# Optimization experiments

Measured on AMD Instinct MI355X. Metric: run time of the kernel, lower is better.

## Reference

```python
"""One inference step of a hybrid diffusion / flow-matching backbone (2 trunk layers).

Every layer applies two sandwich-normalised, adaLN-modulated sub-layers:
  1. a parallel token-mixing sub-layer. One combined input projection of the modulated
     RMSNorm output is split into the columns of three branches:
       A: windowed grouped-query attention (+-128 tokens, 8 q heads / 2 kv heads, learned
          per-head sink logit, 2-D axial rotary on latent tokens, banded 128-token blocks);
       B: 2-D neighbourhood attention over the 64-wide token grid (min(8,ROWS) x 16
          clamped window, keys/values gathered per query row, learned per-head 2-D
          relative-position bias);
       C: FNet-style Fourier mixing (real part of the 2-D DFT over positions x channels)
          on 4 channel groups of 128 channels.
     Each branch is projected to D_MODEL, the branches are merged with per-channel sigmoid
     gates computed from the same normalised input (also columns of the combined
     projection), then one output projection.
  2. a dense SwiGLU FFN.
Context tokens are an un-noised prefix run through the SAME weights, modulated by c_ctx,
and read only context tokens. Latent queries of A and B attend in one softmax to their
latent keys plus all cached context keys. Fourier mixing treats context and latent as
separate sequences.

Inputs:
  x_prompt  (BATCH, SEQ, D_MODEL)          context tokens of new requests (group i)
  x_sample  (DEC_BATCH, DEC_SEQ, D_MODEL)  noisy latent tokens (group ii)
  cache_a_k, cache_a_v (DEC_BATCH, DEPTH, PAST_LEN, A_KV_HEADS, HEAD_DIM)
  cache_b_k, cache_b_v (DEC_BATCH, DEPTH, PAST_LEN, B_HEADS, HEAD_DIM)
  c (DEC_BATCH, D_MODEL) conditioning, c_ctx (D_MODEL,) learned context modulation vector
  weights stacked with a leading DEPTH axis.
Output tuple:
  (y_prompt  (BATCH, SEQ, D_MODEL),
   y_sample  (DEC_BATCH, DEC_SEQ, D_MODEL),
   new_a_k   (BATCH, DEPTH, SEQ, A_KV_HEADS, HEAD_DIM),
   new_a_v   (BATCH, DEPTH, SEQ, A_KV_HEADS, HEAD_DIM),
   new_b_k   (BATCH, DEPTH, SEQ, B_HEADS, HEAD_DIM),
   new_b_v   (BATCH, DEPTH, SEQ, B_HEADS, HEAD_DIM))
"""
import jax, jax.numpy as jnp
from jax import lax
import numpy as np

D_MODEL = 1024
BATCH = 16
SEQ = 256
DEPTH = 2
DEC_BATCH = 4
DEC_SEQ = 1024
PAST_LEN = 256

GRID_W = 64
HEAD_DIM = 64
BRANCH_DIM = D_MODEL // 2
A_Q_HEADS = BRANCH_DIM // HEAD_DIM
A_KV_HEADS = A_Q_HEADS // 4
A_GROUP = A_Q_HEADS // A_KV_HEADS
A_WINDOW = 128
A_BLOCK = 128
B_HEADS = BRANCH_DIM // HEAD_DIM
B_WIN_ROWS = 8
B_WIN_COLS = 16
C_GROUPS = 4
C_GROUP_DIM = BRANCH_DIM // C_GROUPS
N_BRANCH = 3
D_FF = -(-8 * D_MODEL // (3 * 256)) * 256
ROPE_BASE = 10000.0
NORM_EPS = 1e-6
NEG_INF = -1e30
IN_SIZES = (A_Q_HEADS * HEAD_DIM, A_KV_HEADS * HEAD_DIM, A_KV_HEADS * HEAD_DIM,
            B_HEADS * HEAD_DIM, B_HEADS * HEAD_DIM, B_HEADS * HEAD_DIM,
            BRANCH_DIM, N_BRANCH * D_MODEL)
IN_SPLITS = tuple(int(s) for s in np.cumsum(IN_SIZES)[:-1])
D_IN = int(sum(IN_SIZES))


def rms_norm(x, g):
    xf = x.astype(jnp.float32)
    y = xf * lax.rsqrt(jnp.mean(xf * xf, axis=-1, keepdims=True) + NORM_EPS)
    return (y * g.astype(jnp.float32)).astype(x.dtype)


def axial_rope(n_tokens):
    t = jnp.arange(n_tokens, dtype=jnp.int32)
    row = (t // GRID_W).astype(jnp.float32)
    col = (t % GRID_W).astype(jnp.float32)
    n_pairs_axis = HEAD_DIM // 4
    inv = ROPE_BASE ** (-jnp.arange(n_pairs_axis, dtype=jnp.float32) / n_pairs_axis)
    ang = jnp.concatenate([row[:, None] * inv, col[:, None] * inv], axis=-1)
    return jnp.cos(ang), jnp.sin(ang)


def apply_rope(x, cos, sin):
    half = HEAD_DIM // 2
    xf = x.astype(jnp.float32)
    x1, x2 = xf[..., :half], xf[..., half:]
    c = cos[None, :, None, :]
    s = sin[None, :, None, :]
    return jnp.concatenate([x1 * c - x2 * s, x1 * s + x2 * c], axis=-1).astype(x.dtype)


def sink_softmax(s, sink):
    m = jnp.maximum(jnp.max(s, axis=-1, keepdims=True), sink)
    e = jnp.exp(s - m)
    return e / (jnp.sum(e, axis=-1, keepdims=True) + jnp.exp(sink - m))


def combined_projection(h, w_in):
    B, T, _ = h.shape
    qa, ka, va, qb, kb, vb, uc, gates = jnp.split(h @ w_in, IN_SPLITS, axis=-1)
    heads = lambda z, n: z.reshape(B, T, n, HEAD_DIM)
    return (heads(qa, A_Q_HEADS), heads(ka, A_KV_HEADS), heads(va, A_KV_HEADS),
            heads(qb, B_HEADS), heads(kb, B_HEADS), heads(vb, B_HEADS), uc, gates)


def gqa_sink_context(q, k, v, sink):
    B, S = q.shape[:2]
    qg = q.reshape(B, S, A_KV_HEADS, A_GROUP, HEAD_DIM)
    s = jnp.einsum('bqkgd,bskd->bkgqs', qg, k, preferred_element_type=jnp.float32) * HEAD_DIM ** -0.5
    p = sink_softmax(s, sink.astype(jnp.float32).reshape(1, A_KV_HEADS, A_GROUP, 1, 1))
    o = jnp.einsum('bkgqs,bskd->bqkgd', p.astype(v.dtype), v)
    return o.reshape(B, S, A_Q_HEADS * HEAD_DIM)


def window_gqa_latent(q, k, v, ck, cv, sink):
    B, T = q.shape[:2]
    nb = T // A_BLOCK
    qb = q.reshape(B, nb, A_BLOCK, A_KV_HEADS, A_GROUP, HEAD_DIM)
    pad = ((0, 0), (A_BLOCK, A_BLOCK), (0, 0), (0, 0))
    kp = jnp.pad(k, pad)
    vp = jnp.pad(v, pad)
    idx = np.arange(nb)[:, None] * A_BLOCK + np.arange(3 * A_BLOCK)[None, :]
    kb = kp[:, idx]
    vb = vp[:, idx]
    qpos = np.arange(T).reshape(nb, A_BLOCK)
    kpos = idx - A_BLOCK
    valid = ((np.abs(qpos[:, :, None] - kpos[:, None, :]) <= A_WINDOW)
             & (kpos >= 0)[:, None, :] & (kpos < T)[:, None, :])
    scale = HEAD_DIM ** -0.5
    s_band = jnp.einsum('bnqkgd,bnskd->bnkgqs', qb, kb, preferred_element_type=jnp.float32) * scale
    s_band = jnp.where(valid[None, :, None, None], s_band, NEG_INF)
    s_ctx = jnp.einsum('bnqkgd,bpkd->bnkgqp', qb, ck, preferred_element_type=jnp.float32) * scale
    p = sink_softmax(jnp.concatenate([s_band, s_ctx], axis=-1),
                     sink.astype(jnp.float32).reshape(1, 1, A_KV_HEADS, A_GROUP, 1, 1))
    n_band = 3 * A_BLOCK
    o = (jnp.einsum('bnkgqs,bnskd->bnqkgd', p[..., :n_band].astype(v.dtype), vb)
         + jnp.einsum('bnkgqp,bpkd->bnqkgd', p[..., n_band:].astype(cv.dtype), cv))
    return o.reshape(B, T, A_Q_HEADS * HEAD_DIM)


def mha_context(q, k, v):
    B, S = q.shape[:2]
    s = jnp.einsum('bqhd,bshd->bhqs', q, k, preferred_element_type=jnp.float32) * HEAD_DIM ** -0.5
    p = jax.nn.softmax(s, axis=-1)
    o = jnp.einsum('bhqs,bshd->bqhd', p.astype(v.dtype), v)
    return o.reshape(B, S, B_HEADS * HEAD_DIM)


def neighbourhood_latent(q, k, v, ck, cv, rpb):
    B, T, H, D = q.shape
    rows = T // GRID_W
    kr = min(B_WIN_ROWS, rows)
    kc = B_WIN_COLS
    reg = 2 * kc
    ncb = GRID_W // kc
    cols = np.arange(GRID_W)
    win_start = np.clip(cols - kc // 2, 0, GRID_W - kc)
    reg_cols = np.clip(np.arange(ncb) * kc - kc // 2, 0, GRID_W - reg)[:, None] + np.arange(reg)
    q_cols = cols.reshape(ncb, kc)
    ws = win_start[q_cols][:, :, None]
    col_ok = (reg_cols[:, None, :] >= ws) & (reg_cols[:, None, :] < ws + kc)
    dc_idx = np.clip(reg_cols[:, None, :] - q_cols[:, :, None] + B_WIN_COLS - 1, 0, 2 * B_WIN_COLS - 2)
    scale = HEAD_DIM ** -0.5
    qg = q.reshape(B, rows, GRID_W, H, D)
    kg = k.reshape(B, rows, GRID_W, H, D)
    vg = v.reshape(B, rows, GRID_W, H, D)
    n_loc = kr * reg

    def row_block(r):
        r0 = jnp.clip(r - kr // 2, 0, rows - kr)
        k_reg = lax.dynamic_slice_in_dim(kg, r0, kr, axis=1)[:, :, reg_cols]
        v_reg = lax.dynamic_slice_in_dim(vg, r0, kr, axis=1)[:, :, reg_cols]
        q_blk = lax.dynamic_index_in_dim(qg, r, axis=1, keepdims=False).reshape(B, ncb, kc, H, D)
        s_loc = jnp.einsum('bnqhd,bmnshd->bhnqms', q_blk, k_reg, preferred_element_type=jnp.float32) * scale
        row_idx = (r0 + jnp.arange(kr) - r + B_WIN_ROWS - 1)[None, None, :, None]
        bias = rpb[:, row_idx, dc_idx[:, :, None, :]].astype(jnp.float32)
        s_loc = jnp.where(col_ok[None, None, :, :, None, :], s_loc + bias[None], NEG_INF)
        s_loc = s_loc.reshape(B, H, ncb, kc, n_loc)
        s_ctx = jnp.einsum('bnqhd,bphd->bhnqp', q_blk, ck, preferred_element_type=jnp.float32) * scale
        p = jax.nn.softmax(jnp.concatenate([s_loc, s_ctx], axis=-1), axis=-1)
        p_loc = p[..., :n_loc].reshape(B, H, ncb, kc, kr, reg).astype(v.dtype)
        o = (jnp.einsum('bhnqms,bmnshd->bnqhd', p_loc, v_reg)
             + jnp.einsum('bhnqp,bphd->bnqhd', p[..., n_loc:].astype(cv.dtype), cv))
        return o.reshape(B, GRID_W, H * D)

    o = lax.map(row_block, jnp.arange(rows))
    return jnp.moveaxis(o, 0, 1).reshape(B, T, H * D)


def fourier_mix(u):
    B, T, _ = u.shape
    ug = u.reshape(B, T, C_GROUPS, C_GROUP_DIM).astype(jnp.float32)
    f = jnp.fft.fft2(ug, axes=(1, 3), norm='ortho').real
    return f.reshape(B, T, BRANCH_DIM).astype(u.dtype)


def merge_branches(oa, ob, oc, gates, w_branch, w_out):
    ga, gb, gc = jnp.split(gates, N_BRANCH, axis=-1)
    m = (jax.nn.sigmoid(ga) * (oa @ w_branch[0]) + jax.nn.sigmoid(gb) * (ob @ w_branch[1])
         + jax.nn.sigmoid(gc) * (oc @ w_branch[2]))
    return m @ w_out


def swiglu(h, w_ffn_in, w_ffn_out):
    g, u = jnp.split(h @ w_ffn_in, 2, axis=-1)
    return (jax.nn.silu(g) * u) @ w_ffn_out


def trunk_layer(x, mod, g_pre, g_post, w_in_l, w_branch_l, w_out_l, w_ffn_in_l, w_ffn_out_l, attend):
    sh1, sc1, g1, sh2, sc2, g2 = jnp.split(mod, 6, axis=-1)
    h = rms_norm(x, g_pre[0]) * (1 + sc1) + sh1
    qa, ka, va, qb, kb, vb, uc, gates = combined_projection(h, w_in_l)
    oa, ob = attend(qa, ka, va, qb, kb, vb)
    oc = fourier_mix(uc)
    y = merge_branches(oa, ob, oc, gates, w_branch_l, w_out_l)
    x = x + g1 * rms_norm(y, g_post[0])
    h = rms_norm(x, g_pre[1]) * (1 + sc2) + sh2
    x = x + g2 * rms_norm(swiglu(h, w_ffn_in_l, w_ffn_out_l), g_post[1])
    return x, (ka, va, kb, vb)


def setup_inputs(seed: int = 0) -> dict:
    key = jax.random.key(seed)
    ks = jax.random.split(key, 19)
    f32 = jnp.float32
    nrm = lambda k, shape, s: jax.random.normal(k, shape, f32) * s
    return {
        "x_prompt": nrm(ks[0], (BATCH, SEQ, D_MODEL), 1.0),
        "x_sample": nrm(ks[1], (DEC_BATCH, DEC_SEQ, D_MODEL), 1.0),
        "cache_a_k": nrm(ks[2], (DEC_BATCH, DEPTH, PAST_LEN, A_KV_HEADS, HEAD_DIM), 1.0),
        "cache_a_v": nrm(ks[3], (DEC_BATCH, DEPTH, PAST_LEN, A_KV_HEADS, HEAD_DIM), 1.0),
        "cache_b_k": nrm(ks[4], (DEC_BATCH, DEPTH, PAST_LEN, B_HEADS, HEAD_DIM), 1.0),
        "cache_b_v": nrm(ks[5], (DEC_BATCH, DEPTH, PAST_LEN, B_HEADS, HEAD_DIM), 1.0),
        "c": nrm(ks[6], (DEC_BATCH, D_MODEL), 1.0),
        "c_ctx": nrm(ks[7], (D_MODEL,), 1.0),
        "w_ada": nrm(ks[8], (DEPTH, D_MODEL, 6 * D_MODEL), 0.5 * D_MODEL ** -0.5),
        "b_ada": nrm(ks[9], (DEPTH, 6 * D_MODEL), 0.02),
        "norm_pre": 1.0 + nrm(ks[10], (DEPTH, 2, D_MODEL), 0.02),
        "norm_post": 1.0 + nrm(ks[11], (DEPTH, 2, D_MODEL), 0.02),
        "w_in": nrm(ks[12], (DEPTH, D_MODEL, D_IN), D_MODEL ** -0.5),
        "a_sink": nrm(ks[13], (DEPTH, A_Q_HEADS), 1.0),
        "b_rpb": nrm(ks[14], (DEPTH, B_HEADS, 2 * B_WIN_ROWS - 1, 2 * B_WIN_COLS - 1), 0.1),
        "w_branch": nrm(ks[15], (DEPTH, N_BRANCH, BRANCH_DIM, D_MODEL), BRANCH_DIM ** -0.5),
        "w_out": nrm(ks[16], (DEPTH, D_MODEL, D_MODEL), D_MODEL ** -0.5),
        "w_ffn_in": nrm(ks[17], (DEPTH, D_MODEL, 2 * D_FF), D_MODEL ** -0.5),
        "w_ffn_out": nrm(ks[18], (DEPTH, D_FF, D_MODEL), D_FF ** -0.5),
    }


def reference(x_prompt, x_sample, cache_a_k, cache_a_v, cache_b_k, cache_b_v, c, c_ctx,
              w_ada, b_ada, norm_pre, norm_post, w_in, a_sink, b_rpb, w_branch, w_out,
              w_ffn_in, w_ffn_out):
    x = x_prompt
    ak, av, bk, bv = [], [], [], []
    for l in range(DEPTH):
        mod = jax.nn.silu(c_ctx) @ w_ada[l] + b_ada[l]
        x, (ka, va, kb, vb) = trunk_layer(
            x, mod, norm_pre[l], norm_post[l], w_in[l], w_branch[l], w_out[l], w_ffn_in[l], w_ffn_out[l],
            lambda qa, ka, va, qb, kb, vb: (gqa_sink_context(qa, ka, va, a_sink[l]), mha_context(qb, kb, vb)))
        ak.append(ka)
        av.append(va)
        bk.append(kb)
        bv.append(vb)
    y_prompt = x
    new_a_k = jnp.stack(ak, axis=1)
    new_a_v = jnp.stack(av, axis=1)
    new_b_k = jnp.stack(bk, axis=1)
    new_b_v = jnp.stack(bv, axis=1)

    cos, sin = axial_rope(x_sample.shape[1])
    x = x_sample
    for l in range(DEPTH):
        mod = (jax.nn.silu(c) @ w_ada[l] + b_ada[l])[:, None, :]
        x, _ = trunk_layer(
            x, mod, norm_pre[l], norm_post[l], w_in[l], w_branch[l], w_out[l], w_ffn_in[l], w_ffn_out[l],
            lambda qa, ka, va, qb, kb, vb: (
                window_gqa_latent(apply_rope(qa, cos, sin), apply_rope(ka, cos, sin), va,
                                  cache_a_k[:, l], cache_a_v[:, l], a_sink[l]),
                neighbourhood_latent(qb, kb, vb, cache_b_k[:, l], cache_b_v[:, l], b_rpb[l])))
    y_sample = x
    return (y_prompt, y_sample, new_a_k, new_a_v, new_b_k, new_b_v)
```

## Files before the change

### kernel.hip

```cpp
#include <hip/hip_runtime.h>
#include <cstdio>
#include <cstdint>

#ifndef MK_PER_PHASE
#define MK_PER_PHASE 0
#endif

#ifndef DIS
#define DIS 0
#endif
#ifndef PROBE_PH
#define PROBE_PH -1
#define PROBE_REP 1
#endif
#ifndef PROBE_HI
#define PROBE_HI PROBE_PH
#endif
#ifndef FUSED_ROWS
#define FUSED_ROWS 1
#endif
#ifndef PROBE_EPI
#define PROBE_EPI 0
#endif
#ifndef PROBE_BAR
#define PROBE_BAR 0
#endif
#ifndef PROBE_TWICE
#define PROBE_TWICE 0
#endif
#ifndef PREREAD
#define PREREAD 0
#endif
#ifndef PROBE_SKIP
#define PROBE_SKIP 0
#endif
#define LAS __attribute__((address_space(3)))
#define GAS __attribute__((address_space(1)))
typedef unsigned short bf16_t;
typedef short bf16x8 __attribute__((ext_vector_type(8)));
typedef short s16x4 __attribute__((ext_vector_type(4)));
typedef float f32x4 __attribute__((ext_vector_type(4)));
typedef float f32x2 __attribute__((ext_vector_type(2)));
typedef float f32x16 __attribute__((ext_vector_type(16)));
typedef unsigned u32x4 __attribute__((ext_vector_type(4)));
typedef unsigned u32x2 __attribute__((ext_vector_type(2)));
typedef __bf16 bf16x2_t __attribute__((ext_vector_type(2)));

constexpr int DM = 1024, NTOK = 8192, NCTX = 4096, DEPTH = 2, DIN = 5888, DFF = 2816, DFF2 = 5632;
constexpr int OUT_NAK = 8388608, OUT_NAV = 9437184, OUT_NBK = 10485760, OUT_NBV = 14680064, OUT_TOTAL = 18874368;
constexpr float LOG2E = 1.4426950408889634f;
constexpr float QSCALE = 0.125f * LOG2E;
constexpr float NORM_EPS = 1e-6f;
constexpr float NEGBIG = -1e30f, MINIT = -1e20f;

constexpr size_t MiB = 1u << 20;
constexpr size_t WS_CTL = 0, CTL_ZERO_BYTES = 64 * 1024;
constexpr size_t WS_MOD = 1 * MiB;
constexpr size_t WS_ROPEC = 1 * MiB + 256 * 1024;
constexpr size_t WS_ROPES = 1 * MiB + 384 * 1024;
constexpr size_t WS_DFTC = 2 * MiB;
constexpr size_t WS_CKA = 3 * MiB, WS_CVAT = 3 * MiB + 512 * 1024;
constexpr size_t WS_CKB = 4 * MiB, WS_CVBT = 6 * MiB;
constexpr size_t WS_DFTL = 8 * MiB;
constexpr size_t WS_W = 12 * MiB, W_LAYER = 34 * MiB;
constexpr size_t W_IN = 0, W_BR = 11 * MiB + 512 * 1024, W_OUT = W_BR + 4 * MiB, W_F1 = W_OUT + 2 * MiB, W_F2 = W_F1 + 11 * MiB;
constexpr size_t WS_H = 80 * MiB;
constexpr size_t WS_QA = 96 * MiB, WS_KA = 104 * MiB, WS_VAT = 106 * MiB, WS_QB = 108 * MiB, WS_KB = 116 * MiB, WS_VBT = 124 * MiB, WS_UT = 132 * MiB;
constexpr size_t WS_MB = 96 * MiB;
constexpr size_t WS_G = 140 * MiB;
constexpr size_t WS_AB = 140 * MiB;
constexpr size_t WS_OC = 188 * MiB;
constexpr size_t WS_Y = 188 * MiB;
constexpr size_t WS_END = 220 * MiB;
static_assert(W_F2 + 5 * MiB + 512 * 1024 == W_LAYER, "weight map");
constexpr size_t WS_XS = 1 * MiB + 512 * 1024;
constexpr int CW_XCNT = 8192;
constexpr int CW_MODCNT = 512;
constexpr int CW_BAR = 1024;

constexpr int RING_BYTES = 147456;
constexpr int LDSCTL_OFF = RING_BYTES, MISC_OFF = LDSCTL_OFF + 320;
constexpr int TW_OFF = RING_BYTES + 1024;
constexpr int EXCH_OFF = 155648;
constexpr int LDS_BYTES = 163840;
constexpr int NWAVES = 8;

__device__ __forceinline__ unsigned f2bf(float f) { unsigned u = __builtin_bit_cast(unsigned, f); return (u + 0x7fffu + ((u >> 16) & 1u)) >> 16; }
__device__ __forceinline__ unsigned pk2(float lo, float hi) { f32x2 v = {lo, hi}; bf16x2_t b = __builtin_convertvector(v, bf16x2_t); return __builtin_bit_cast(unsigned, b); }
__device__ __forceinline__ u32x2 pk4(f32x4 v) { u32x2 r; r.x = pk2(v[0], v[1]); r.y = pk2(v[2], v[3]); return r; }
__device__ __forceinline__ void st8(void* p, u32x2 v) { *(u32x2*)p = v; }
__device__ __forceinline__ void st16f(float* p, f32x4 v) { *(f32x4*)p = v; }
__device__ __forceinline__ void st16u(void* p, u32x4 v) { *(u32x4*)p = v; }
__device__ __forceinline__ void st2(bf16_t* p, unsigned v) { *p = (bf16_t)v; }
__device__ __forceinline__ float bf2f(unsigned short b) { return __builtin_bit_cast(float, (unsigned)b << 16); }
__device__ __forceinline__ f32x4 ld_bf4(const bf16_t* p) { const u32x2 w = *(const u32x2*)p; f32x4 r; r[0] = __builtin_bit_cast(float, w.x << 16); r[1] = __builtin_bit_cast(float, w.x & 0xffff0000u);
    r[2] = __builtin_bit_cast(float, w.y << 16); r[3] = __builtin_bit_cast(float, w.y & 0xffff0000u); return r; }
__device__ __forceinline__ float shx(float v, int o, int lane) { return __builtin_bit_cast(float, __builtin_amdgcn_ds_bpermute((lane ^ o) << 2, __builtin_bit_cast(int, v))); }
__device__ __forceinline__ float wave_sum(float v, int lane) {
#pragma unroll
    for (int o = 1; o < 64; o <<= 1) v += shx(v, o, lane);
    return v;
}
__device__ __forceinline__ float fast_rcp(float x) { return __builtin_amdgcn_rcpf(x); }
__device__ __forceinline__ float sigmoidf_(float x) { x = fminf(fmaxf(x, -30.f), 30.f); return fast_rcp(1.f + __builtin_amdgcn_exp2f(-x * LOG2E)); }

__device__ __forceinline__ int opaque_tid() { int t = threadIdx.x; asm volatile("" : "+v"(t)); return t; }
namespace pg8 {
constexpr int BM = 256, BK = 64, HALF = 128, HTB = HALF * BK * 2, STAGE_BYTES = 8 * HTB, NXCD = 8, WGM = 8;
__host__ __device__ __forceinline__ int lds_byte(int r, int c) { const int st = (r >> 4) * 2 + (c >> 5), rr = r & 15, cc = c & 31, ob = rr * 64 + cc * 2; return st * 1024 + (ob ^ (((ob >> 9) & 1) << 5)); }
__host__ __device__ __forceinline__ void stage_rc(int b, int& R, int& C) { const int st = b / 1024, sb = b % 1024, swz = sb ^ (((sb >> 9) & 1) << 5); R = (st >> 1) * 16 + swz / 64; C = (st & 1) * 32 + (swz % 64) / 2; }

struct Unit { int pm, pn, tag; unsigned A, B; };
struct Dims { int K, lda, ldb; };

__device__ __forceinline__ void tile_of(int L, int nM, int nN, int& pm, int& pn) {
    const int nwg = nM * nN; int wgid = L;
    { const int q = nwg / NXCD, r = nwg % NXCD, xcd = wgid % NXCD, off = wgid / NXCD; wgid = (xcd < r ? xcd * (q + 1) : r * (q + 1) + (xcd - r) * q) + off; }
    const int nig = WGM * nN, gid = wgid / nig, fm = gid * WGM, gsz = (nM - fm) < WGM ? (nM - fm) : WGM;
    pm = fm + ((wgid % nig) % gsz); pn = (wgid % nig) / gsz;
}
__device__ __forceinline__ bool tile_local(int i, int c, int mpx, int nN, int& pm, int& pn) {
    const int L = i * 32 + (c & 31); if (L >= mpx * nN) return false;
    pm = (c >> 5) * mpx + (L & (mpx - 1)); pn = L / mpx; return true; }
struct GridSched {
    unsigned A, B; int nM, nN, G, c; unsigned tA, tB; int lm;
    __device__ __forceinline__ bool next(int i, Unit& u) const {
        if (lm) { if (!tile_local(i, c, nM >> 3, nN, u.pm, u.pn)) return false; }
        else { const int L = i * G + c; if (L >= nM * nN) return false; tile_of(L, nM, nN, u.pm, u.pn); }
        u.tag = 0; u.A = A + (unsigned)u.pm * tA; u.B = B + (unsigned)u.pn * tB; return true;
    }
};

template <class Epi, class Sched>
__device__ __forceinline__ void gemm_phase(LAS unsigned char* lds, const unsigned char* wsb, const Dims g, const Sched& S, const Epi& E) {
    const int tid = opaque_tid(), wid = __builtin_amdgcn_readfirstlane(tid >> 6), lane = tid & 63, wr = wid >> 2, wc = wid & 3, fr = lane & 15, fq = lane >> 4;
    int K = g.K, lda_ = g.lda, ldb_ = g.ldb;
    asm volatile("" : "+s"(K), "+s"(lda_), "+s"(ldb_));
    const int nt = K / BK;
    unsigned voffA, voffB;
    { int R, C; stage_rc(tid * 16, R, C); voffA = (unsigned)(R * lda_ + C) * 2u; voffB = (unsigned)(R * ldb_ + C) * 2u; }
    const unsigned qvoffA = 64u * lda_ * 2u, qvoffB = 64u * ldb_ * 2u;
    constexpr unsigned kstep = BK * 2;
    constexpr int aux_voffA = 0, aux_voffB = 0;
    const unsigned hstepA = (unsigned)HALF * lda_ * 2u, hstepB = (unsigned)HALF * ldb_ * 2u;
    const unsigned ldsw = (unsigned)wid * 1024u;
    const int aoff = lds_byte(wr * 64 + fr, fq * 8), boff = lds_byte(wc * 32 + fr, fq * 8);
#define PG8_SA(b, h) (((b) * 2 + (h)) * HTB)
#define PG8_SB(b, h) ((4 + (b) * 2 + (h)) * HTB)
#define PG8_STAGE(bufoff, gbase, voff) do { _Pragma("unroll") for (int _i = 0; _i < 2; ++_i) \
        __builtin_amdgcn_global_load_lds((const unsigned*)((const char*)wsb + (size_t)((gbase) + _i * q##voff) + (voff)), (LAS unsigned*)(lds + (bufoff) + ldsw + _i * 8192), 16, 0, aux_##voff); } while (0)
#define PG8_LDA(dst, b, h) do { _Pragma("unroll") for (int m = 0; m < 4; ++m) _Pragma("unroll") for (int k = 0; k < 2; ++k) dst[m][k] = *(const LAS bf16x8*)(lds + PG8_SA(b, h) + aoff + m * 2048 + k * 1024); } while (0)
#define PG8_LDB(dst, b, h) do { _Pragma("unroll") for (int n = 0; n < 2; ++n) _Pragma("unroll") for (int k = 0; k < 2; ++k) dst[n][k] = *(const LAS bf16x8*)(lds + PG8_SB(b, h) + boff + n * 2048 + k * 1024); } while (0)
#define PG8_MMA(ai, bj, At, Bt) do { __builtin_amdgcn_s_setprio(1); _Pragma("unroll") for (int m = 0; m < 4; ++m) _Pragma("unroll") for (int n = 0; n < 2; ++n) _Pragma("unroll") for (int k = 0; k < 2; ++k) \
        acc[ai][bj][m][n] = __builtin_amdgcn_mfma_f32_16x16x32_bf16(Bt[n][k], At[m][k], acc[ai][bj][m][n], 0, 0, 0); __builtin_amdgcn_s_setprio(0); } while (0)
#define PG8_WAIT_V(n) asm volatile("s_waitcnt vmcnt(" #n ")" ::: "memory")
#define PG8_WAIT_L(n) asm volatile("s_waitcnt lgkmcnt(" #n ")" ::: "memory")
#define PG8_BAR __builtin_amdgcn_s_barrier()
#define PG8_SCHED __builtin_amdgcn_sched_barrier(0)
    Unit cur, nxt; int ui = 0;
    if (!S.next(0, cur)) return;
    f32x4 acc[2][2][4][2];
#pragma unroll
    for (int a = 0; a < 2; ++a)
#pragma unroll
        for (int b = 0; b < 2; ++b)
#pragma unroll
            for (int m = 0; m < 4; ++m)
#pragma unroll
                for (int n = 0; n < 2; ++n) acc[a][b][m][n] = (f32x4){0.f, 0.f, 0.f, 0.f};
    bf16x8 At[4][2], B0[2][2], B1[2][2];
    unsigned cA = cur.A, cB = cur.B;
    PG8_STAGE(PG8_SB(0, 0), cB, voffB); PG8_STAGE(PG8_SB(0, 1), cB + hstepB, voffB); PG8_STAGE(PG8_SA(0, 0), cA, voffA); PG8_STAGE(PG8_SA(0, 1), cA + hstepA, voffA);
    if (wr == 1) PG8_BAR;
    PG8_WAIT_V(2); PG8_BAR;
    PG8_STAGE(PG8_SB(1, 0), cB + kstep, voffB); PG8_STAGE(PG8_SA(1, 0), cA + kstep, voffA); PG8_STAGE(PG8_SB(1, 1), cB + hstepB + kstep, voffB);
    PG8_WAIT_V(6); PG8_BAR;
    for (;;) {
        const bool has_next = S.next(ui + 1, nxt);
        const unsigned nA = has_next ? nxt.A : cA, nB = has_next ? nxt.B : cB;
        for (int t = 0; t < nt; t += 2) {
            const bool last = (t == nt - 2);
            const unsigned a1 = cA + (unsigned)(t + 1) * kstep;
            const unsigned a2 = last ? nA : cA + (unsigned)(t + 2) * kstep, b2 = last ? nB : cB + (unsigned)(t + 2) * kstep;
            const unsigned a3 = a2 + kstep, b3 = b2 + kstep;
            PG8_LDB(B0, 0, 0); PG8_LDB(B1, 0, 1); PG8_SCHED; PG8_LDA(At, 0, 0); PG8_STAGE(PG8_SA(1, 1), a1 + hstepA, voffA);
            PG8_WAIT_V(8); PG8_WAIT_L(0); PG8_BAR; PG8_MMA(0, 0, At, B0); PG8_MMA(0, 1, At, B1); PG8_BAR; PG8_SCHED;
            PG8_LDA(At, 0, 1); PG8_STAGE(PG8_SB(0, 0), b2, voffB); PG8_STAGE(PG8_SB(0, 1), b2 + hstepB, voffB); PG8_STAGE(PG8_SA(0, 0), a2, voffA);
            PG8_WAIT_V(8); PG8_WAIT_L(0); PG8_BAR; PG8_MMA(1, 0, At, B0); PG8_MMA(1, 1, At, B1); PG8_BAR; PG8_SCHED;
            PG8_LDB(B0, 1, 0); PG8_LDB(B1, 1, 1); PG8_SCHED; PG8_LDA(At, 1, 0); PG8_STAGE(PG8_SA(0, 1), a2 + hstepA, voffA);
            PG8_WAIT_V(8); PG8_WAIT_L(0); PG8_BAR; PG8_MMA(0, 0, At, B0); PG8_MMA(0, 1, At, B1); PG8_BAR; PG8_SCHED;
            PG8_LDA(At, 1, 1); PG8_STAGE(PG8_SB(1, 0), b3, voffB); PG8_STAGE(PG8_SB(1, 1), b3 + hstepB, voffB); PG8_STAGE(PG8_SA(1, 0), a3, voffA);
            PG8_WAIT_V(8); PG8_WAIT_L(0); PG8_BAR; PG8_MMA(1, 0, At, B0); PG8_MMA(1, 1, At, B1); PG8_BAR; PG8_SCHED;
        }
        if (wr == 0) PG8_BAR;
        const bool keep = E.template run<2>(acc, cur, wr, wc, fr, fq);
        if (!has_next) break;
        if (!keep) {
#pragma unroll
            for (int a = 0; a < 2; ++a)
#pragma unroll
                for (int b = 0; b < 2; ++b)
#pragma unroll
                    for (int m = 0; m < 4; ++m)
#pragma unroll
                        for (int n = 0; n < 2; ++n) acc[a][b][m][n] = (f32x4){0.f, 0.f, 0.f, 0.f};
        }
        cur = nxt; cA = nA; cB = nB; ++ui;
        if (wr == 1) PG8_BAR;
    }
    PG8_WAIT_V(0);
    PG8_BAR;
#undef PG8_SA
#undef PG8_SB
#undef PG8_STAGE
#undef PG8_LDA
#undef PG8_LDB
#undef PG8_MMA
#undef PG8_WAIT_V
#undef PG8_WAIT_L
#undef PG8_BAR
#undef PG8_SCHED
}


template <class Epi, class Sched>
__device__ __forceinline__ void gemm_phase_hm(LAS unsigned char* lds, const unsigned char* wsb, const Dims g, const Sched& S, const Epi& E) {
    const int tid = opaque_tid(), wid = __builtin_amdgcn_readfirstlane(tid >> 6), lane = tid & 63, wr = wid >> 2, wc = wid & 3, fr = lane & 15, fq = lane >> 4;
    int K = g.K, lda_ = g.lda, ldb_ = g.ldb;
    asm volatile("" : "+s"(K), "+s"(lda_), "+s"(ldb_));
    const int nt = K / BK;
    unsigned voffA, voffB;
    { int R, C; stage_rc(tid * 16, R, C); voffA = (unsigned)(R * lda_ + C) * 2u; voffB = (unsigned)(R * ldb_ + C) * 2u; }
    const unsigned qvoffA = 64u * lda_ * 2u, qvoffB = 64u * ldb_ * 2u;
    constexpr unsigned kstep = BK * 2;
    constexpr int aux_voffA = 0, aux_voffB = 0;
    const unsigned hstepB = (unsigned)HALF * ldb_ * 2u;
    const unsigned ldsw = (unsigned)wid * 1024u;
    const int aoff = lds_byte(wr * 64 + fr, fq * 8), boff = lds_byte(wc * 32 + fr, fq * 8);
    constexpr int SLOT = 3 * HTB;
#define HM_STAGE(bufoff, gbase, voff) do { _Pragma("unroll") for (int _i = 0; _i < 2; ++_i) \
        __builtin_amdgcn_global_load_lds((const unsigned*)((const char*)wsb + (size_t)((gbase) + _i * q##voff) + (voff)), (LAS unsigned*)(lds + (bufoff) + ldsw + _i * 8192), 16, 0, aux_##voff); } while (0)
#define HM_STAGE3(so, gb, ga) do { HM_STAGE((so), (gb), voffB); HM_STAGE((so) + HTB, (gb) + hstepB, voffB); HM_STAGE((so) + 2 * HTB, (ga), voffA); } while (0)
#define HM_LDA(dst, so) do { _Pragma("unroll") for (int m = 0; m < 4; ++m) _Pragma("unroll") for (int k = 0; k < 2; ++k) dst[m][k] = *(const LAS bf16x8*)(lds + (so) + 2 * HTB + aoff + m * 2048 + k * 1024); } while (0)
#define HM_LDB(dst, so, h) do { _Pragma("unroll") for (int n = 0; n < 2; ++n) _Pragma("unroll") for (int k = 0; k < 2; ++k) dst[n][k] = *(const LAS bf16x8*)(lds + (so) + (h) * HTB + boff + n * 2048 + k * 1024); } while (0)
#define HM_MMA(bj, At, Bt) do { __builtin_amdgcn_s_setprio(1); _Pragma("unroll") for (int m = 0; m < 4; ++m) _Pragma("unroll") for (int n = 0; n < 2; ++n) _Pragma("unroll") for (int k = 0; k < 2; ++k) \
        acc[0][bj][m][n] = __builtin_amdgcn_mfma_f32_16x16x32_bf16(Bt[n][k], At[m][k], acc[0][bj][m][n], 0, 0, 0); __builtin_amdgcn_s_setprio(0); } while (0)
#define HM_WAIT_V(n) asm volatile("s_waitcnt vmcnt(" #n ")" ::: "memory")
#define HM_WAIT_L(n) asm volatile("s_waitcnt lgkmcnt(" #n ")" ::: "memory")
#define HM_BAR __builtin_amdgcn_s_barrier()
#define HM_SCHED __builtin_amdgcn_sched_barrier(0)
    Unit cur, nxt; int ui = 0;
    if (!S.next(0, cur)) return;
    f32x4 acc[1][2][4][2];
#pragma unroll
    for (int b = 0; b < 2; ++b)
#pragma unroll
        for (int m = 0; m < 4; ++m)
#pragma unroll
            for (int n = 0; n < 2; ++n) acc[0][b][m][n] = (f32x4){0.f, 0.f, 0.f, 0.f};
    bf16x8 At[4][2], B0[2][2], B1[2][2];
    unsigned cA = cur.A, cB = cur.B;
    HM_STAGE3(0, cB, cA);
    if (wr == 1) HM_BAR;
    HM_WAIT_V(0); HM_BAR;
    HM_STAGE3(SLOT, cB + kstep, cA + kstep);
    HM_BAR;
    int rs = 0;
    for (;;) {
        const bool has_next = S.next(ui + 1, nxt);
        const unsigned nA = has_next ? nxt.A : cA, nB = has_next ? nxt.B : cB;
        for (int t = 0; t < nt; ++t) {
            const unsigned a2 = (t + 2 < nt) ? cA + (unsigned)(t + 2) * kstep : nA + (unsigned)(t + 2 - nt) * kstep;
            const unsigned b2 = (t + 2 < nt) ? cB + (unsigned)(t + 2) * kstep : nB + (unsigned)(t + 2 - nt) * kstep;
            const int so = rs * SLOT, sn = (rs == 0 ? 2 : rs - 1) * SLOT;
            HM_LDB(B0, so, 0); HM_LDB(B1, so, 1); HM_SCHED; HM_LDA(At, so); HM_STAGE3(sn, b2, a2);
            HM_WAIT_V(6); HM_WAIT_L(0); HM_BAR; HM_MMA(0, At, B0); HM_MMA(1, At, B1); HM_BAR; HM_SCHED;
            rs = rs == 2 ? 0 : rs + 1;
        }
        if (wr == 0) HM_BAR;
        const bool keep = E.template run<1>(acc, cur, wr, wc, fr, fq);
        if (!has_next) break;
        if (!keep) {
#pragma unroll
            for (int b = 0; b < 2; ++b)
#pragma unroll
                for (int m = 0; m < 4; ++m)
#pragma unroll
                    for (int n = 0; n < 2; ++n) acc[0][b][m][n] = (f32x4){0.f, 0.f, 0.f, 0.f};
        }
        cur = nxt; cA = nA; cB = nB; ++ui;
        if (wr == 1) HM_BAR;
    }
    HM_WAIT_V(0);
    HM_BAR;
#undef HM_STAGE
#undef HM_STAGE3
#undef HM_LDA
#undef HM_LDB
#undef HM_MMA
#undef HM_WAIT_V
#undef HM_WAIT_L
#undef HM_BAR
#undef HM_SCHED
}

struct EpiF32 { float* O; int ldc;
    template <int NAI> __device__ __forceinline__ bool run(f32x4 (&acc)[NAI][2][4][2], const Unit& u, int wr, int wc, int fr, int fq) const {
        const int row0 = u.pm * (HALF * NAI) + wr * 64 + fr, col0 = u.pn * BM + wc * 32 + 4 * fq;
#pragma unroll
        for (int ai = 0; ai < NAI; ++ai)
#pragma unroll
            for (int m = 0; m < 4; ++m) { float* rp = O + (size_t)(row0 + ai * HALF + m * 16) * ldc + col0;
#pragma unroll
                for (int bj = 0; bj < 2; ++bj)
#pragma unroll
                    for (int n = 0; n < 2; ++n) st16f(rp + bj * HALF + n * 16, acc[ai][bj][m][n]); }
        return false; } };
struct EpiBf16 { bf16_t* O; int ldc;
    template <int NAI> __device__ __forceinline__ bool run(f32x4 (&acc)[NAI][2][4][2], const Unit& u, int wr, int wc, int fr, int fq) const {
        const int row0 = u.pm * (HALF * NAI) + wr * 64 + fr, col0 = u.pn * BM + wc * 32 + 4 * fq;
#pragma unroll
        for (int ai = 0; ai < NAI; ++ai)
#pragma unroll
            for (int m = 0; m < 4; ++m) { bf16_t* rp = O + (size_t)(row0 + ai * HALF + m * 16) * ldc + col0;
#pragma unroll
                for (int bj = 0; bj < 2; ++bj)
#pragma unroll
                    for (int n = 0; n < 2; ++n) st8(rp + bj * HALF + n * 16, pk4(acc[ai][bj][m][n])); }
        return false; } };
struct EpiBf16Probe { bf16_t* O; int ldc;
    template <int NAI> __device__ __forceinline__ bool run(f32x4 (&acc)[2][2][4][2], const Unit& u, int wr, int wc, int fr, int fq) const {
        const int row0 = u.pm * BM + wr * 64 + fr, col0 = (u.pn & 7) * BM + wc * 32 + 4 * fq;
#pragma unroll
        for (int ai = 0; ai < 2; ++ai)
#pragma unroll
            for (int m = 0; m < 4; ++m) { bf16_t* rp = O + (size_t)(row0 + ai * HALF + m * 16) * ldc + col0;
#pragma unroll
                for (int bj = 0; bj < 2; ++bj)
#pragma unroll
                    for (int n = 0; n < 2; ++n) st8(rp + bj * HALF + n * 16, pk4(acc[ai][bj][m][n])); }
        return false; } };
struct EpiSwiGLU { bf16_t* O;
    template <int NAI> __device__ __forceinline__ bool run(f32x4 (&acc)[2][2][4][2], const Unit& u, int wr, int wc, int fr, int fq) const {
        const int row0 = u.pm * BM + wr * 64 + fr;
#pragma unroll
        for (int ai = 0; ai < 2; ++ai)
#pragma unroll
            for (int m = 0; m < 4; ++m) { bf16_t* rp = O + (size_t)(row0 + ai * HALF + m * 16) * DFF;
#pragma unroll
                for (int bj = 0; bj < 2; ++bj) { const int oc = 16 * (8 * u.pn + 4 * bj + wc) + 4 * fq; const f32x4 gg = acc[ai][bj][m][0], uu = acc[ai][bj][m][1]; f32x4 o;
#pragma unroll
                    for (int i = 0; i < 4; ++i) { const float e = __builtin_amdgcn_exp2f(-gg[i] * LOG2E); o[i] = gg[i] * fast_rcp(1.f + e) * uu[i]; }
                    st8(rp + oc, pk4(o)); } }
        return false; } };
struct EpiBranch { const bf16_t* G; bf16_t* O;
    template <int NAI> __device__ __forceinline__ bool run(f32x4 (&acc)[NAI][2][4][2], const Unit& u, int wr, int wc, int fr, int fq) const {
        const int tag = u.tag; if (tag == 2) return true;
        const int row0 = u.pm * (HALF * NAI) + wr * 64 + fr, col0 = u.pn * BM + wc * 32 + 4 * fq;
#pragma unroll
        for (int ai = 0; ai < NAI; ++ai)
#pragma unroll
            for (int m = 0; m < 4; ++m) { const size_t row = (size_t)(row0 + ai * HALF + m * 16); const bf16_t* gp = G + row * 3072 + col0;
#pragma unroll
                for (int bj = 0; bj < 2; ++bj)
#pragma unroll
                    for (int n = 0; n < 2; ++n) { const int co = bj * HALF + n * 16;
                        if (tag == 3) { const f32x4 gc = ld_bf4(gp + 2048 + co); st8(O + row * DM + col0 + co, pk4(acc[ai][bj][m][n] * gc)); }
                        else { const f32x4 g0 = ld_bf4(gp + tag * 1024 + co), g1 = ld_bf4(gp + (tag + 1) * 1024 + co); f32x4 r;
#pragma unroll
                            for (int i = 0; i < 4; ++i) r[i] = g0[i] * fast_rcp(g1[i]);
                            acc[ai][bj][m][n] = acc[ai][bj][m][n] * r; } } }
        return tag != 3; } };
typedef GAS unsigned gu32_t;
struct EpiRow { GAS unsigned char* ws; GAS float* out; const float* x0; const float* x1; const float* npre; const float* npost; LAS unsigned char* lds; int l, which;
    template <int NAI> __device__ __forceinline__ bool run(f32x4 (&acc)[NAI][2][4][2], const Unit& u, int wr, int wc, int fr, int fq) const {
        static_assert(NAI == 1, "fused row epilogue: 128-row tiles only");
        const int lane = fq * 16 + fr, wid = wr * 4 + wc, tid = wid * 64 + lane;
        unsigned char* const wsg = (unsigned char*)ws; float* const X = (float*)out;
        const float* mod = (const float*)(wsg + WS_MOD); bf16_t* const H = (bf16_t*)(wsg + WS_H);
        LAS float* P = (LAS float*)(lds + EXCH_OFF); LAS float* S = P + 512;
        const int pm = u.pm, pn = u.pn, row0 = pm * 128; const int ci = row0 < NCTX ? 0 : 1 + ((row0 - NCTX) >> 10);
        int lh = l, wh = 1; if (which == 2) { lh = l + 1; wh = 0; }
        const bool has_h = lh < DEPTH; const int lhc = has_h ? lh : 0;
        gu32_t* cnt0 = (gu32_t*)(ws + WS_CTL) + CW_XCNT + ((l * 2 + (which - 1)) * 2) * 1024 + pm * 16;
        GAS float* slots = (GAS float*)(ws + WS_XS);
        const int colw = pn * 256 + wc * 32 + 4 * fq;
        auto stats = [&](int e) {
#pragma unroll
            for (int m = 0; m < 4; ++m) { float sq = 0.f;
#pragma unroll
                for (int bj = 0; bj < 2; ++bj)
#pragma unroll
                    for (int n = 0; n < 2; ++n) { const f32x4 v = acc[0][bj][m][n]; sq += (v[0] * v[0] + v[1] * v[1]) + (v[2] * v[2] + v[3] * v[3]); }
                sq += shx(sq, 16, lane); sq += shx(sq, 32, lane);
                if (fq == 0) P[(wr * 64 + m * 16 + fr) * 4 + wc] = sq; }
            asm volatile("s_waitcnt lgkmcnt(0)" ::: "memory"); __builtin_amdgcn_s_barrier(); asm volatile("" ::: "memory");
            if (tid < 128) { const float t = (P[tid * 4 + 0] + P[tid * 4 + 1]) + (P[tid * 4 + 2] + P[tid * 4 + 3]);
                __hip_atomic_store(slots + ((size_t)e * NTOK + row0 + tid) * 4 + pn, t, __ATOMIC_RELAXED, __HIP_MEMORY_SCOPE_AGENT); }
            asm volatile("s_waitcnt vmcnt(0)" ::: "memory");
            if (tid < 128 && lane == 0) __hip_atomic_fetch_add(cnt0 + e * 1024, 1u, __ATOMIC_RELAXED, __HIP_MEMORY_SCOPE_AGENT);
            if (wid == 0) {
                for (int sp = 0; sp < 400000; ++sp) { if ((unsigned)__builtin_amdgcn_readfirstlane(__hip_atomic_load(cnt0 + e * 1024, __ATOMIC_RELAXED, __HIP_MEMORY_SCOPE_AGENT)) >= 8u) break; __builtin_amdgcn_s_sleep(2); }
                asm volatile("" ::: "memory");
            }
            asm volatile("s_waitcnt vmcnt(0) lgkmcnt(0)" ::: "memory"); __builtin_amdgcn_s_barrier(); asm volatile("" ::: "memory");
            if (tid < 128) { const GAS float* sp4 = slots + ((size_t)e * NTOK + row0 + tid) * 4; float tot = 0.f;
#pragma unroll
                for (int t = 0; t < 4; ++t) tot += __hip_atomic_load(sp4 + t, __ATOMIC_RELAXED, __HIP_MEMORY_SCOPE_AGENT);
                S[tid] = 1.0f / sqrtf(tot * (1.0f / DM) + NORM_EPS); }
            asm volatile("s_waitcnt lgkmcnt(0)" ::: "memory"); __builtin_amdgcn_s_barrier(); asm volatile("" ::: "memory");
        };
        {
            f32x4 xv[4][2][2];
#pragma unroll
            for (int m = 0; m < 4; ++m) { const int row = row0 + wr * 64 + m * 16 + fr;
                const float* xs = (l == 0 && which == 1) ? (row < NCTX ? x0 + (size_t)row * DM : x1 + (size_t)(row - NCTX) * DM) : X + (size_t)row * DM;
#pragma unroll
                for (int bj = 0; bj < 2; ++bj)
#pragma unroll
                    for (int n = 0; n < 2; ++n) xv[m][bj][n] = *(const f32x4*)(xs + colw + 128 * bj + 16 * n); }
            const float* gate = mod + (size_t)(l * 5 + ci) * 6144 + (which == 1 ? 2048 : 5120); const float* gpo = npost + (size_t)(l * 2 + (which - 1)) * DM;
            f32x4 gg[2][2];
#pragma unroll
            for (int bj = 0; bj < 2; ++bj)
#pragma unroll
                for (int n = 0; n < 2; ++n) { const int c0 = colw + 128 * bj + 16 * n; gg[bj][n] = *(const f32x4*)(gpo + c0) * *(const f32x4*)(gate + c0); }
            stats(0);
#pragma unroll
            for (int bj = 0; bj < 2; ++bj)
#pragma unroll
                for (int n = 0; n < 2; ++n) { const int c0 = colw + 128 * bj + 16 * n;
#pragma unroll
                    for (int m = 0; m < 4; ++m) { const int rl = wr * 64 + m * 16 + fr; const float rstd = S[rl];
                        const f32x4 xn = xv[m][bj][n] + gg[bj][n] * (acc[0][bj][m][n] * rstd); acc[0][bj][m][n] = xn; *(GAS f32x4*)(X + (size_t)(row0 + rl) * DM + c0) = xn; } }
        }
        if (has_h) {
            const float* gpr = npre + (size_t)(lhc * 2 + wh) * DM; const float* mm = mod + (size_t)(lhc * 5 + ci) * 6144 + (wh ? 3072 : 0);
            f32x4 gs[2][2], sh[2][2];
#pragma unroll
            for (int bj = 0; bj < 2; ++bj)
#pragma unroll
                for (int n = 0; n < 2; ++n) { const int c0 = colw + 128 * bj + 16 * n; gs[bj][n] = *(const f32x4*)(gpr + c0) * (1.0f + *(const f32x4*)(mm + 1024 + c0)); sh[bj][n] = *(const f32x4*)(mm + c0); }
            stats(1);
#pragma unroll
            for (int bj = 0; bj < 2; ++bj)
#pragma unroll
                for (int n = 0; n < 2; ++n) { const int c0 = colw + 128 * bj + 16 * n;
#pragma unroll
                    for (int m = 0; m < 4; ++m) { const int rl = wr * 64 + m * 16 + fr; const float rstd = S[rl];
                        st8(H + (size_t)(row0 + rl) * DM + c0, pk4((acc[0][bj][m][n] * rstd) * gs[bj][n] + sh[bj][n])); } }
        }
        return false; } };
struct EpiIn { GAS unsigned char* ws; GAS float* out; int layer;
    __device__ __forceinline__ void tstore(f32x4 (&acc)[2][2][4][2], int bj, bf16_t* buf, int RB, int cvb, float* fo, int fld, int pm, int wr, int wc, int fr, int fq) const {
        const bool lat = pm >= 16; const int T = lat ? 1024 : 256;
#pragma unroll
        for (int n = 0; n < 2; ++n) { const int cv = cvb + 32 * wc + 16 * n + 4 * fq;
#pragma unroll
            for (int ai = 0; ai < 2; ++ai)
#pragma unroll
                for (int m = 0; m < 4; ++m) { int tok = pm * 256 + ai * 128 + wr * 64 + m * 16 + fr; asm volatile("" : "+v"(tok)); const f32x4 v = acc[ai][bj][m][n];
                    int bb, t; if (lat) { bb = (tok - NCTX) >> 10; t = (tok - NCTX) & 1023; } else { bb = tok >> 8; t = tok & 255; }
                    bf16_t* p = buf + (unsigned)((lat ? RB * 4096 : 0) + (bb * RB + cv) * T + t);
#pragma unroll
                    for (int i = 0; i < 4; ++i) st2(p + i * T, f2bf(v[i]));
                    if (!lat && fo) __builtin_nontemporal_store(v, (GAS f32x4*)(fo + (unsigned)(((bb * 2 + layer) * 256 + t) * fld + cv))); } } }
    __device__ __forceinline__ void nstore(f32x4 (&acc)[2][2][4][2], int bj, bf16_t* buf, int ld, int cb, float sc, float* fo, int pm, int wr, int wc, int fr, int fq) const {
        const bool lat = pm >= 16;
#pragma unroll
        for (int n = 0; n < 2; ++n) { const int col = cb + 32 * wc + 16 * n + 4 * fq;
#pragma unroll
            for (int ai = 0; ai < 2; ++ai)
#pragma unroll
                for (int m = 0; m < 4; ++m) { int tok = pm * 256 + ai * 128 + wr * 64 + m * 16 + fr; asm volatile("" : "+v"(tok)); const f32x4 v = acc[ai][bj][m][n];
                    st8(buf + (unsigned)(tok * ld + col), pk4(v * sc));
                    if (!lat && fo) { const int bb = tok >> 8, t = tok & 255; __builtin_nontemporal_store(v, (GAS f32x4*)(fo + (unsigned)(((bb * 2 + layer) * 256 + t) * ld + col))); } } } }
    template <int NAI> __device__ __forceinline__ bool run(f32x4 (&acc)[2][2][4][2], const Unit& u, int wr, int wc, int fr, int fq) const {
        unsigned char* const wsg = (unsigned char*)ws; float* const outg = (float*)out;
        bf16_t* const Qa = (bf16_t*)(wsg + WS_QA); bf16_t* const Ka = (bf16_t*)(wsg + WS_KA); bf16_t* const VaT = (bf16_t*)(wsg + WS_VAT); bf16_t* const Qb = (bf16_t*)(wsg + WS_QB);
        bf16_t* const Kb = (bf16_t*)(wsg + WS_KB); bf16_t* const VbT = (bf16_t*)(wsg + WS_VBT); bf16_t* const UT = (bf16_t*)(wsg + WS_UT); bf16_t* const G = (bf16_t*)(wsg + WS_G);
        const float* const ropec = (const float*)(wsg + WS_ROPEC); const float* const ropes = (const float*)(wsg + WS_ROPES);
        const int pm = u.pm; const bool lat = pm >= 16;
#pragma unroll
        for (int bj = 0; bj < 2; ++bj) {
            const int cb = u.pn * 256 + bj * 128;
            if (cb < 640) {
                const bool isq = cb < 512; const int head = ((isq ? cb : cb - 512) >> 6) + (wc >> 1); const int dlo = 16 * (wc & 1) + 4 * fq;
#pragma unroll
                for (int ai = 0; ai < 2; ++ai)
#pragma unroll
                    for (int m = 0; m < 4; ++m) { int tok = pm * 256 + ai * 128 + wr * 64 + m * 16 + fr; asm volatile("" : "+v"(tok)); const f32x4 v0 = acc[ai][bj][m][0], v1 = acc[ai][bj][m][1]; f32x4 o0 = v0, o1 = v1;
                        if (lat) { const int t = (tok - NCTX) & 1023; const f32x4 c = *(const f32x4*)(ropec + t * 32 + dlo), s = *(const f32x4*)(ropes + t * 32 + dlo); o0 = v0 * c - v1 * s; o1 = v0 * s + v1 * c; }
                        if (isq) { bf16_t* p = Qa + (unsigned)(tok * 512 + head * 64 + dlo); st8(p, pk4(o0 * QSCALE)); st8(p + 32, pk4(o1 * QSCALE)); }
                        else { bf16_t* p = Ka + (unsigned)(tok * 128 + head * 64 + dlo); st8(p, pk4(o0)); st8(p + 32, pk4(o1));
                            if (!lat) { const int bb = tok >> 8, t = tok & 255; float* fo = outg + (unsigned)(OUT_NAK + ((bb * 2 + layer) * 256 + t) * 128 + head * 64 + dlo); __builtin_nontemporal_store(o0, (GAS f32x4*)fo); __builtin_nontemporal_store(o1, (GAS f32x4*)(fo + 32)); } } }
            }
            else if (cb < 768)  tstore(acc, bj, VaT, 128, cb - 640, outg + OUT_NAV, 128, pm, wr, wc, fr, fq);
            else if (cb < 1280) nstore(acc, bj, Qb, 512, cb - 768, QSCALE, nullptr, pm, wr, wc, fr, fq);
            else if (cb < 1792) nstore(acc, bj, Kb, 512, cb - 1280, 1.f, outg + OUT_NBK, pm, wr, wc, fr, fq);
            else if (cb < 2304) tstore(acc, bj, VbT, 512, cb - 1792, outg + OUT_NBV, 512, pm, wr, wc, fr, fq);
            else if (cb < 2816) tstore(acc, bj, UT, 512, cb - 2304, nullptr, 0, pm, wr, wc, fr, fq);
            else {
#pragma unroll
                for (int n = 0; n < 2; ++n) { const int col = cb - 2816 + 32 * wc + 16 * n + 4 * fq;
#pragma unroll
                    for (int ai = 0; ai < 2; ++ai)
#pragma unroll
                        for (int m = 0; m < 4; ++m) { int tok = pm * 256 + ai * 128 + wr * 64 + m * 16 + fr; asm volatile("" : "+v"(tok)); const f32x4 v = acc[ai][bj][m][n]; f32x4 o;
#pragma unroll
                            for (int i = 0; i < 4; ++i) o[i] = sigmoidf_(v[i]);
                            st8(G + (unsigned)(tok * 3072 + col), pk4(o)); } }
            }
        }
        return false; } };
}

typedef GAS unsigned gu32;
#define RLX_AGENT __ATOMIC_RELAXED, __HIP_MEMORY_SCOPE_AGENT
#define XB_TMO      128
#define XB_XCNT(j)  (256  + 64 * (j))
#define XB_XSUB(j)  (1280 + 64 * (j))
#define XB_XGEN(j)  (2304 + 64 * (j))
#define XB_TOP      3328
#define XB_TOPGEN   3392
#define XCD_BAR_WORDS 3456
#define XB_LSUB(j)  (3520 + 64 * (j))
#define XB_LGEN(j)  (4096 + 64 * (j))
#define XB_SPIN_CAP (1u << 18)
__device__ __forceinline__ unsigned xb_ld(unsigned* p)              { return __hip_atomic_load(p, __ATOMIC_RELAXED, __HIP_MEMORY_SCOPE_AGENT); }
__device__ __forceinline__ unsigned xb_add(unsigned* p, unsigned v) { return __hip_atomic_fetch_add(p, v, __ATOMIC_RELAXED, __HIP_MEMORY_SCOPE_AGENT); }
__device__ __forceinline__ unsigned xb_xcc_id() { return (unsigned)__builtin_amdgcn_s_getreg((3 << 11) | 20) & 0xFu; }
#define XB_SPIN(cond, bar) do { unsigned _sp = 0; while (cond) { __builtin_amdgcn_s_sleep(1); \
    if ((++_sp & 255u) == 0u) { if (xb_ld(&(bar)[XB_TMO])) break; if (_sp > XB_SPIN_CAP) { atomicAdd(&(bar)[XB_TMO], 1u); break; } } } } while (0)
struct XcdBarrier { unsigned* bar; unsigned x; volatile LAS unsigned* st; };
__device__ __forceinline__ XcdBarrier xcd_barrier_post(unsigned* bar, volatile LAS unsigned* st) {
    XcdBarrier b; b.bar = bar; b.x = xb_xcc_id(); b.st = st;
    if (threadIdx.x == 0) { const unsigned r = xb_add(&bar[XB_XCNT(b.x)], 1u); st[3] = r; st[4] = b.x; }
    return b;
}
__device__ __forceinline__ void xcd_barrier_complete(unsigned* bar, unsigned x, unsigned& nloc, unsigned& nx, unsigned& uni) {
    const unsigned G = gridDim.x * gridDim.y * gridDim.z;
    unsigned sum, cnt, mine, ok, sp = 0u;
    for (;;) {
        sum = 0u; cnt = 0u; mine = 0u; ok = 1u;
#pragma unroll
        for (unsigned j = 0; j < 16; ++j) { const unsigned c = xb_ld(&bar[XB_XCNT(j)]); sum += c; cnt += (c > 0u) ? 1u : 0u; mine = (j == x) ? c : mine; ok &= (c == (j < 8u ? 32u : 0u)) ? 1u : 0u; }
        if (sum == G) break;
        __builtin_amdgcn_s_sleep(1);
        if ((++sp & 255u) == 0u) { if (xb_ld(&bar[XB_TMO])) break; if (sp > XB_SPIN_CAP) { atomicAdd(&bar[XB_TMO], 1u); break; } }
    }
    nloc = mine > 0u ? mine : 1u; nx = cnt > 0u ? cnt : 1u; uni = (ok != 0u && sum == G && G == 256u) ? 1u : 0u;
}
__device__ __forceinline__ void xcd_barrier(const XcdBarrier& b) {
    asm volatile("s_waitcnt vmcnt(0)" ::: "memory");
    __syncthreads();
    if (threadIdx.x == 0) {
        unsigned* bar = b.bar; asm volatile("" : "+s"(bar));
        __builtin_amdgcn_s_waitcnt(0);
        asm volatile("buffer_inv sc1" ::: "memory");
        unsigned nloc = b.st[0], nx = b.st[1];
        if (nloc == 0u) { unsigned uni; xcd_barrier_complete(bar, b.x, nloc, nx, uni); b.st[0] = nloc; b.st[1] = nx; b.st[2] = uni; }
        const unsigned old = xb_add(&bar[XB_XSUB(b.x)], 1u);
        const unsigned gen = old / nloc;
        if (old + 1u == (gen + 1u) * nloc) {
            __builtin_amdgcn_fence(__ATOMIC_RELEASE, "agent");
            asm volatile("s_waitcnt vmcnt(0)" ::: "memory");
            const unsigned og = xb_add(&bar[XB_TOP], 1u);
            const unsigned tg = og / nx;
            if (og + 1u == (tg + 1u) * nx) xb_add(&bar[XB_TOPGEN], 1u);
            else XB_SPIN(xb_ld(&bar[XB_TOPGEN]) == tg, bar);
            xb_add(&bar[XB_XGEN(b.x)], 1u);
            asm volatile("s_waitcnt vmcnt(0)" ::: "memory");
        } else {
            XB_SPIN(xb_ld(&bar[XB_XGEN(b.x)]) == gen, bar);
            asm volatile("s_waitcnt vmcnt(0)" ::: "memory");
        }
    }
    __syncthreads();
}

__device__ __forceinline__ void xcd_local_barrier(const XcdBarrier& b) {
    asm volatile("s_waitcnt vmcnt(0)" ::: "memory");
    __syncthreads();
    if (threadIdx.x == 0) {
        unsigned* bar = b.bar; asm volatile("" : "+s"(bar));
        const unsigned x = b.st[4];
        __builtin_amdgcn_s_waitcnt(0);
        asm volatile("buffer_inv sc1" ::: "memory");
        const unsigned old = xb_add(&bar[XB_LSUB(x)], 1u), gen = old >> 5;
        if ((old & 31u) == 31u) (void)xb_add(&bar[XB_LGEN(x)], 1u);
        else XB_SPIN(xb_ld(&bar[XB_LGEN(x)]) == gen, bar);
        asm volatile("s_waitcnt vmcnt(0)" ::: "memory");
    }
    __syncthreads();
}

struct Args { const float* in[19]; float* out; unsigned char* ws; int ph_lo, ph_hi; };
struct Frame {
    LAS unsigned char* lds; int vcu, G, lm;
    GAS float* out; GAS unsigned char* ws;
};
typedef const __attribute__((address_space(4))) Args* ArgsP;
#define INP(k) ((const float*)(const GAS float*)(args->in[k]))
#define WSP(T, off) ((T*)(GAS T*)(F.ws + (off)))

__device__ __forceinline__ int rowmap(int mode, int n) {
    if (mode == 1) { if (n < 640) { const int d = n & 63; return (n & ~63) + 32 * ((d & 31) >> 4) + 16 * (d >> 5) + (d & 15); } return n; }
    if (mode == 2) { const int nn = n >= DFF ? 1 : 0, jj = n - nn * DFF; return 32 * (jj >> 4) + 16 * nn + (jj & 15); }
    return n;
}
__device__ __forceinline__ void p0_transpose_item(const float* W, int K, int N, bf16_t* WT, int mode, int item, int lane) {
    const int nblk = N >> 6, kb = item / nblk, nb = item - kb * nblk, g = lane >> 4, c = lane & 15;
    const float* src = W + (size_t)(kb * 32 + 8 * g) * N + nb * 64 + 4 * c;
    f32x4 v[8];
#pragma unroll
    for (int j = 0; j < 8; ++j) v[j] = __builtin_nontemporal_load((const f32x4*)(src + (size_t)j * N));
    bf16_t* dst = WT + kb * 32 + 8 * g;
#pragma unroll
    for (int e = 0; e < 4; ++e) { u32x4 o; o.x = pk2(v[0][e], v[1][e]); o.y = pk2(v[2][e], v[3][e]); o.z = pk2(v[4][e], v[5][e]); o.w = pk2(v[6][e], v[7][e]);
        st16u(dst + (size_t)rowmap(mode, nb * 64 + 4 * c + e) * K, o); }
}
struct TItem { const float* W; bf16_t* WT; int K, N, mode, kb, nb; };
__device__ __forceinline__ void titem_load(const TItem& t, f32x4 (&v)[8], int lane) {
    const float* src = t.W + (size_t)(t.kb * 32 + 8 * (lane >> 4)) * t.N + t.nb * 64 + 4 * (lane & 15);
#pragma unroll
    for (int j = 0; j < 8; ++j) v[j] = __builtin_nontemporal_load((const f32x4*)(src + (size_t)j * t.N));
}
__device__ __forceinline__ void titem_store(const TItem& t, const f32x4 (&v)[8], int lane) {
    bf16_t* dst = t.WT + t.kb * 32 + 8 * (lane >> 4);
#pragma unroll
    for (int e = 0; e < 4; ++e) { u32x4 o; o.x = pk2(v[0][e], v[1][e]); o.y = pk2(v[2][e], v[3][e]); o.z = pk2(v[4][e], v[5][e]); o.w = pk2(v[6][e], v[7][e]);
        *(u32x4*)(dst + (size_t)rowmap(t.mode, t.nb * 64 + 4 * (lane & 15) + e) * t.K) = o; }
}
__device__ __forceinline__ void p0_fold_item(const float* Wc, bf16_t* WtBr, int item, int lane) {
    const int ct = item & 3, nt = (item >> 2) & 31, g = (item >> 7) & 3, cs = item >> 9;
    const int r = lane & 31, hh = lane >> 5, c = ct * 32 + r;
    const float* ap = Wc + (size_t)(g * 128 + hh) * DM + nt * 32 + r;
    f32x16 acc;
#pragma unroll
    for (int i = 0; i < 16; ++i) acc[i] = 0.f;
#pragma unroll 8
    for (int st = 0; st < 64; ++st) {
        const float a = ap[(size_t)(2 * st) * DM];
        float sv, cv; sincospif((float)(((2 * st + hh) * c) & 127) * (1.0f / 64.0f), &sv, &cv);
        const float bq = (cs ? -sv : cv) * 0.08838834764831845f;
        acc = __builtin_amdgcn_mfma_f32_32x32x2f32(a, bq, acc, 0, 0, 0);
    }
    bf16_t* o = WtBr + (size_t)(2 + cs) * DM * 512 + g * 128 + c;
#pragma unroll
    for (int i = 0; i < 16; ++i) st2(o + (size_t)(nt * 32 + (i & 3) + 8 * (i >> 2) + 4 * hh) * 512, f2bf(acc[i]));
}
__device__ __forceinline__ void p0_prologue(Frame& F, ArgsP args) {
    asm volatile("" : "+s"(args));
    const int tid = opaque_tid(), lane = tid & 63, wave = __builtin_amdgcn_readfirstlane(tid >> 6);
    const int gw = F.vcu * NWAVES + wave, NGW = F.G * NWAVES;
#if PREREAD
    {
        const int szs[6] = {2 * DM * 6144, 2 * DM * DIN, 2 * 3 * 512 * DM, 2 * DM * DM, 2 * DM * DFF2, 2 * DFF * DM};
        const int idx[6] = {8, 12, 15, 16, 17, 18};
        float accs = 0.f;
#pragma unroll
        for (int a = 0; a < 6; ++a) { const f32x4* src = (const f32x4*)(a == 0 ? INP(8) : a == 1 ? INP(12) : a == 2 ? INP(15) : a == 3 ? INP(16) : a == 4 ? INP(17) : INP(18)); const int n4 = szs[a] / 4;
            for (int i = gw * 256 + lane; i < n4; i += NGW * 256) { f32x4 t0 = src[i], t1 = i + 64 < n4 ? src[i + 64] : t0, t2 = i + 128 < n4 ? src[i + 128] : t0, t3 = i + 192 < n4 ? src[i + 192] : t0; accs += t0[0] + t1[1] + t2[2] + t3[3]; } }
        if (accs == 123.456f) WSP(float, WS_MOD)[0] = accs;
    }
#endif
    {
        LAS float* sc = (LAS float*)F.lds;
        LAS float* part = (LAS float*)(F.lds + 32768);
        for (int i = tid; i < 5 * 1024; i += NWAVES * 64) { const int ci = i >> 10, k = i & 1023; const float v = ci == 0 ? INP(7)[k] : INP(6)[(ci - 1) * 1024 + k]; sc[i] = v * sigmoidf_(v); }
        __syncthreads();
        for (int item = F.vcu; item < 192; item += F.G) {
            const int l = item / 96, j0 = (item % 96) * 64; const int kb = wave * 128; const float* W = INP(8) + (size_t)l * DM * 6144 + (size_t)kb * 6144 + j0 + lane;
            float a[5] = {0.f, 0.f, 0.f, 0.f, 0.f};
            for (int k0 = 0; k0 < 128; k0 += 32) { float w[32];
#pragma unroll
                for (int u = 0; u < 32; ++u) w[u] = __builtin_nontemporal_load(W + (size_t)(k0 + u) * 6144);
#pragma unroll
                for (int u = 0; u < 32; ++u)
#pragma unroll
                    for (int ci = 0; ci < 5; ++ci) a[ci] += sc[ci * 1024 + kb + k0 + u] * w[u]; }
#pragma unroll
            for (int ci = 0; ci < 5; ++ci) part[(wave * 5 + ci) * 64 + lane] = a[ci];
            __syncthreads();
            if (wave < 5) { float sm = 0.f;
#pragma unroll
                for (int w = 0; w < 8; ++w) sm += part[(w * 5 + wave) * 64 + lane];
                __hip_atomic_store((GAS float*)(WSP(float, WS_MOD) + (size_t)(l * 5 + wave) * 6144 + j0 + lane), sm + INP(9)[l * 6144 + j0 + lane], __ATOMIC_RELAXED, __HIP_MEMORY_SCOPE_AGENT); }
            asm volatile("s_waitcnt vmcnt(0)" ::: "memory");
            __syncthreads();
            if (tid == 0) __hip_atomic_fetch_add((GAS unsigned*)(F.ws + WS_CTL) + CW_MODCNT, 1u, __ATOMIC_RELAXED, __HIP_MEMORY_SCOPE_AGENT);
        }
    }
    {
        constexpr int I_IN = 32 * (DIN / 64), I_BR = 16 * 16, I_OUT = 32 * 16, I_F1 = 32 * (DFF2 / 64), I_F2 = (DFF / 32) * 16;
        constexpr int NIT = I_IN + 2 * I_BR + I_OUT + I_F1 + I_F2;
        auto decode = [&](int it) -> TItem {
            const int l = it >= NIT ? 1 : 0; int r = it - l * NIT; unsigned char* wl = (unsigned char*)F.ws + WS_W + (size_t)l * W_LAYER; TItem t;
            if (r < I_IN) { t.W = INP(12) + (size_t)l * DM * DIN; t.K = DM; t.N = DIN; t.WT = (bf16_t*)(wl + W_IN); t.mode = 1; }
            else if ((r -= I_IN) < I_BR) { t.W = INP(15) + (size_t)(l * 3 + 0) * 512 * DM; t.K = 512; t.N = DM; t.WT = (bf16_t*)(wl + W_BR); t.mode = 0; }
            else if ((r -= I_BR) < I_BR) { t.W = INP(15) + (size_t)(l * 3 + 1) * 512 * DM; t.K = 512; t.N = DM; t.WT = (bf16_t*)(wl + W_BR) + (size_t)DM * 512; t.mode = 0; }
            else if ((r -= I_BR) < I_OUT) { t.W = INP(16) + (size_t)l * DM * DM; t.K = DM; t.N = DM; t.WT = (bf16_t*)(wl + W_OUT); t.mode = 0; }
            else if ((r -= I_OUT) < I_F1) { t.W = INP(17) + (size_t)l * DM * DFF2; t.K = DM; t.N = DFF2; t.WT = (bf16_t*)(wl + W_F1); t.mode = 2; }
            else { r -= I_F1; t.W = INP(18) + (size_t)l * DFF * DM; t.K = DFF; t.N = DM; t.WT = (bf16_t*)(wl + W_F2); t.mode = 0; }
            const int nblk = t.N >> 6; t.kb = r / nblk; t.nb = r - t.kb * nblk; return t; };
        for (int it = gw; it < 2 * NIT; it += 2 * NGW) {
            const bool two = it + NGW < 2 * NIT; const TItem ta = decode(it), tb = decode(two ? it + NGW : it);
            f32x4 va[8], vb[8];
            titem_load(ta, va, lane); if (two) titem_load(tb, vb, lane);
            titem_store(ta, va, lane); if (two) titem_store(tb, vb, lane);
        }
        for (int it = gw; it < 2048; it += NGW) { const int l = it >> 10; p0_fold_item(INP(15) + (size_t)(l * 3 + 2) * 512 * DM, (bf16_t*)((unsigned char*)F.ws + WS_W + (size_t)l * W_LAYER + W_BR), it & 1023, lane); }
    }
    for (int it = gw; it < 128 + 512; it += NGW) {
        if (it < 128) { const int bl = it >> 4; p0_transpose_item(INP(3) + (size_t)bl * 256 * 128, 256, 128, WSP(bf16_t, WS_CVAT) + (size_t)bl * 128 * 256, 0, it & 15, lane); }
        else { const int r = it - 128, bl = r >> 6; p0_transpose_item(INP(5) + (size_t)bl * 256 * 512, 256, 512, WSP(bf16_t, WS_CVBT) + (size_t)bl * 512 * 256, 0, r & 63, lane); }
    }
    {
        const int gt = gw * 64 + lane, NT = NGW * 64;
        GAS bf16_t* dc = (GAS bf16_t*)WSP(bf16_t, WS_DFTC); GAS bf16_t* dl = (GAS bf16_t*)WSP(bf16_t, WS_DFTL);
        for (int i = gt; i < 65536; i += NT) { const int a = i >> 8, b = i & 255; float sv, cv; sincospif((float)((a * b) & 255) * (1.0f / 128.0f), &sv, &cv); dc[i] = (bf16_t)f2bf(cv * 0.0625f); dc[65536 + i] = (bf16_t)f2bf(sv * 0.0625f); }
        for (int i = gt; i < 1048576; i += NT) { const int a = i >> 10, b = i & 1023; float sv, cv; sincospif((float)((a * b) & 1023) * (1.0f / 512.0f), &sv, &cv); dl[i] = (bf16_t)f2bf(cv * 0.03125f); dl[1048576 + i] = (bf16_t)f2bf(sv * 0.03125f); }
        GAS float* rc = (GAS float*)WSP(float, WS_ROPEC); GAS float* rs = (GAS float*)WSP(float, WS_ROPES);
        for (int i = gt; i < 32768; i += NT) { const int t = i >> 5, p = i & 31; const float pos = (float)(p < 16 ? (t >> 6) : (t & 63)); const float inv = powf(10000.0f, -(float)(p & 15) * (1.0f / 16.0f));
            const float ang = pos * inv; rc[i] = cosf(ang); rs[i] = sinf(ang); }
        const f32x4* cak = (const f32x4*)INP(2); const f32x4* cbk = (const f32x4*)INP(4);
        GAS u32x2* CKa = (GAS u32x2*)WSP(u32x2, WS_CKA); GAS u32x2* CKb = (GAS u32x2*)WSP(u32x2, WS_CKB);
        for (int i = gt; i < 65536; i += NT) CKa[i] = pk4(cak[i]);
        for (int i = gt; i < 262144; i += NT) CKb[i] = pk4(cbk[i]);
    }
    if (wave == 0) {
        for (int sp = 0; sp < 400000; ++sp) { if ((unsigned)__builtin_amdgcn_readfirstlane(__hip_atomic_load((GAS unsigned*)(F.ws + WS_CTL) + CW_MODCNT, __ATOMIC_RELAXED, __HIP_MEMORY_SCOPE_AGENT)) >= 192u) break; __builtin_amdgcn_s_sleep(2); }
        __builtin_amdgcn_fence(__ATOMIC_ACQUIRE, "agent");
    }
    asm volatile("s_waitcnt vmcnt(0) lgkmcnt(0)" ::: "memory"); __syncthreads();
}

__device__ __forceinline__ void row_phase(Frame& F, ArgsP args, int l, int which) {
    asm volatile("" : "+s"(args));
    const int tid = opaque_tid(), lane = tid & 63, wave = __builtin_amdgcn_readfirstlane(tid >> 6);
    const int gw = F.vcu * NWAVES + wave, NGW = F.G * NWAVES;
    const float* mod = WSP(float, WS_MOD); const bf16_t* Y = WSP(bf16_t, WS_Y); bf16_t* H = WSP(bf16_t, WS_H); float* const outp = (float*)F.out;
    int lh = l, wh = 0;
    if (which == 1) wh = 1; else if (which == 2) { lh = l + 1; wh = 0; }
    const bool has_h = lh < DEPTH; const int lhc = has_h ? lh : 0;
    f32x4 gpo[4], gpr[4];
    { const float* gp = INP(11) + (size_t)(l * 2 + (which == 0 ? 0 : which - 1)) * DM; const float* gq = INP(10) + (size_t)(lhc * 2 + wh) * DM;
#pragma unroll
      for (int j = 0; j < 4; ++j) { gpo[j] = *(const f32x4*)(gp + 256 * j + 4 * lane); gpr[j] = *(const f32x4*)(gq + 256 * j + 4 * lane); } }
    for (int m0 = gw; m0 < NTOK; m0 += 2 * NGW) {
        f32x4 x[2][4], gt[2][4], sh[2][4], sc[2][4]; u32x2 yb[2][4];
#pragma unroll
        for (int r = 0; r < 2; ++r) { const int m = m0 + r * NGW; const int ci = m < NCTX ? 0 : 1 + ((m - NCTX) >> 10);
            const float* xsrc = (which == 0 || (which == 1 && l == 0)) ? (m < NCTX ? INP(0) + (size_t)m * DM : INP(1) + (size_t)(m - NCTX) * DM) : outp + (size_t)m * DM;
            const float* gate = mod + (size_t)(l * 5 + ci) * 6144 + (which == 1 ? 2048 : 5120); const float* mm = mod + (size_t)(lhc * 5 + ci) * 6144 + (wh ? 3072 : 0);
#pragma unroll
            for (int j = 0; j < 4; ++j) { x[r][j] = *(const f32x4*)(xsrc + 256 * j + 4 * lane);
                if (which != 0) { yb[r][j] = *(const u32x2*)(Y + (size_t)m * DM + 256 * j + 4 * lane); gt[r][j] = *(const f32x4*)(gate + 256 * j + 4 * lane); }
                if (has_h) { sh[r][j] = *(const f32x4*)(mm + 256 * j + 4 * lane); sc[r][j] = *(const f32x4*)(mm + 1024 + 256 * j + 4 * lane); } } }
#pragma unroll
        for (int r = 0; r < 2; ++r) { const int m = m0 + r * NGW;
            if (which != 0) {
                f32x4 y[4]; float s = 0.f;
#pragma unroll
                for (int j = 0; j < 4; ++j) { const u32x2 w = yb[r][j]; y[j][0] = __builtin_bit_cast(float, w.x << 16); y[j][1] = __builtin_bit_cast(float, w.x & 0xffff0000u); y[j][2] = __builtin_bit_cast(float, w.y << 16); y[j][3] = __builtin_bit_cast(float, w.y & 0xffff0000u);
                    s += (y[j][0] * y[j][0] + y[j][1] * y[j][1]) + (y[j][2] * y[j][2] + y[j][3] * y[j][3]); }
                const float rstd = 1.0f / sqrtf(wave_sum(s, lane) * (1.0f / DM) + NORM_EPS);
#pragma unroll
                for (int j = 0; j < 4; ++j) { x[r][j] = x[r][j] + gt[r][j] * (y[j] * rstd * gpo[j]); st16f(outp + (size_t)m * DM + 256 * j + 4 * lane, x[r][j]); }
            }
            if (has_h) {
                float s = 0.f;
#pragma unroll
                for (int j = 0; j < 4; ++j) s += (x[r][j][0] * x[r][j][0] + x[r][j][1] * x[r][j][1]) + (x[r][j][2] * x[r][j][2] + x[r][j][3] * x[r][j][3]);
                const float rstd = 1.0f / sqrtf(wave_sum(s, lane) * (1.0f / DM) + NORM_EPS);
#pragma unroll
                for (int j = 0; j < 4; ++j) { const f32x4 h = (x[r][j] * rstd * gpr[j]) * (1.0f + sc[r][j]) + sh[r][j]; st8(H + (size_t)m * DM + 256 * j + 4 * lane, pk4(h)); }
            }
        }
    }
}

#define MFMA32(a, b, c) __builtin_amdgcn_mfma_f32_32x32x16_bf16((a), (b), (c), 0, 0, 0)
constexpr int ATT_KPITCH = 144;
constexpr int ATT_VT_OFF = 69120;
__device__ __forceinline__ int crow0(int r) { return (r & 3) + 8 * (r >> 2); }
template <int SEGLEN, int NU>
__device__ __forceinline__ void stage_k_issue(u32x4 (&v)[NU], const bf16_t* src, int nrows, int segstride, int ldk, int tid) {
#pragma unroll
    for (int u = 0; u < NU; ++u) { const int x = tid + NWAVES * 64 * u, r0 = x >> 3, r = r0 < nrows ? r0 : nrows - 1, c = x & 7, sg = r / SEGLEN, j = r - sg * SEGLEN;
        v[u] = *(const u32x4*)(src + (size_t)(sg * segstride + j) * ldk + c * 8); }
}
template <int NU>
__device__ __forceinline__ void stage_k_commit(const u32x4 (&v)[NU], LAS unsigned char* dst, int nrows, int tid) {
#pragma unroll
    for (int u = 0; u < NU; ++u) { const int x = tid + NWAVES * 64 * u, r = x >> 3, c = x & 7;
        if (r < nrows) *(LAS u32x4*)(dst + r * ATT_KPITCH + c * 16) = v[u]; }
}
template <int SEGLEN, int NU>
__device__ __forceinline__ void stage_vt_issue(u32x2 (&v)[2][NU], const bf16_t* src, int NK, int segstride, int T, int tid) {
    const int d0 = tid >> 4, sub = tid & 15;
#pragma unroll
    for (int ps = 0; ps < 2; ++ps)
#pragma unroll
        for (int u = 0; u < NU; ++u) { const int k0 = 4 * (sub + 16 * u), k = k0 < NK ? k0 : NK - 4, sg = k / SEGLEN, j = k - sg * SEGLEN;
            v[ps][u] = *(const u32x2*)(src + (size_t)(d0 + 32 * ps) * T + sg * segstride + j); }
}
template <int NU>
__device__ __forceinline__ void stage_vt_commit(const u32x2 (&v)[2][NU], LAS unsigned char* dst, int NK, int pitchB, int tid) {
    const int d0 = tid >> 4, sub = tid & 15;
#pragma unroll
    for (int ps = 0; ps < 2; ++ps)
#pragma unroll
        for (int u = 0; u < NU; ++u) { const int k = 4 * (sub + 16 * u);
            if (k < NK) *(LAS u32x2*)(dst + (d0 + 32 * ps) * pitchB + k * 2) = v[ps][u]; }
}
template <int MASK>
__device__ __forceinline__ void att_tile(const LAS unsigned char* kp, const LAS unsigned char* vp0, const LAS unsigned char* vp1, const bf16x8 (&qf)[4], f32x16& o0, f32x16& o1, float& m, float& l, int mi0, bool rowok, const LAS float* tb, int lane) {
    bf16x8 kf[4];
#pragma unroll
    for (int st = 0; st < 4; ++st) kf[st] = *(const LAS bf16x8*)(kp + 32 * st);
    s16x4 v0l[2], v0h[2], v1l[2], v1h[2];
#pragma unroll
    for (int s = 0; s < 2; ++s) { v0l[s] = *(const LAS s16x4*)(vp0 + 32 * s); v0h[s] = *(const LAS s16x4*)(vp0 + 32 * s + 16); v1l[s] = *(const LAS s16x4*)(vp1 + 32 * s); v1h[s] = *(const LAS s16x4*)(vp1 + 32 * s + 16); }
    f32x16 sc;
#pragma unroll
    for (int r = 0; r < 16; ++r) sc[r] = 0.f;
#pragma unroll
    for (int st = 0; st < 4; ++st) sc = MFMA32(kf[st], qf[st], sc);
    if (MASK == 2) {
#pragma unroll
        for (int r = 0; r < 16; ++r) { const int d = mi0 + crow0(r); if ((unsigned)(d + 128) > 256u) sc[r] = NEGBIG; }
    }
    if (MASK == 3) {
#pragma unroll
        for (int r = 0; r < 16; ++r) { const bool ok = rowok && ((unsigned)(crow0(r) - mi0) < 16u); sc[r] = ok ? sc[r] + tb[crow0(r)] : NEGBIG; }
    }
    float mx = sc[0];
#pragma unroll
    for (int r = 1; r < 16; ++r) mx = fmaxf(mx, sc[r]);
    mx = fmaxf(mx, shx(mx, 32, lane));
    const float mn = fmaxf(m, mx), alpha = __builtin_amdgcn_exp2f(m - mn); m = mn;
    float ps = 0.f;
#pragma unroll
    for (int r = 0; r < 16; ++r) { sc[r] = __builtin_amdgcn_exp2f(sc[r] - mn); ps += sc[r]; }
    l = l * alpha + ps;
#pragma unroll
    for (int r = 0; r < 16; ++r) { o0[r] *= alpha; o1[r] *= alpha; }
    u32x4 p0, p1;
    p0.x = pk2(sc[0], sc[1]); p0.y = pk2(sc[2], sc[3]); p0.z = pk2(sc[4], sc[5]); p0.w = pk2(sc[6], sc[7]);
    p1.x = pk2(sc[8], sc[9]); p1.y = pk2(sc[10], sc[11]); p1.z = pk2(sc[12], sc[13]); p1.w = pk2(sc[14], sc[15]);
    const bf16x8 pb0 = __builtin_bit_cast(bf16x8, p0), pb1 = __builtin_bit_cast(bf16x8, p1);
#define VF(lo, hi) (bf16x8){lo[0], lo[1], lo[2], lo[3], hi[0], hi[1], hi[2], hi[3]}
    o0 = MFMA32(VF(v0l[0], v0h[0]), pb0, o0); o0 = MFMA32(VF(v0l[1], v0h[1]), pb1, o0);
    o1 = MFMA32(VF(v1l[0], v1h[0]), pb0, o1); o1 = MFMA32(VF(v1l[1], v1h[1]), pb1, o1);
#undef VF
}
__device__ __forceinline__ float half_max(float v) { const auto rr = __builtin_amdgcn_permlane32_swap(__builtin_bit_cast(unsigned, v), __builtin_bit_cast(unsigned, v), false, false);
    return fmaxf(__builtin_bit_cast(float, rr[0]), __builtin_bit_cast(float, rr[1])); }
template <int MASK, bool LATEV = false>
__device__ __forceinline__ void att_tile2(const LAS unsigned char* kpA, const LAS unsigned char* vA0, const LAS unsigned char* vA1, int miA, bool okA, const LAS float* tbA,
                                          const LAS unsigned char* kpB, const LAS unsigned char* vB0, const LAS unsigned char* vB1, int miB, bool okB, const LAS float* tbB,
                                          const bf16x8 (&qf)[4], f32x16& o0, f32x16& o1, float& m, float& l) {
    f32x16 sa, sb;
#pragma unroll
    for (int r = 0; r < 16; ++r) { sa[r] = 0.f; sb[r] = 0.f; }
    {
        bf16x8 ka[4], kb[4];
#pragma unroll
        for (int st = 0; st < 4; ++st) { ka[st] = *(const LAS bf16x8*)(kpA + 32 * st); kb[st] = *(const LAS bf16x8*)(kpB + 32 * st); }
#pragma unroll
        for (int st = 0; st < 4; ++st) { sa = MFMA32(ka[st], qf[st], sa); sb = MFMA32(kb[st], qf[st], sb); }
    }
    s16x4 a0l[2], a0h[2], a1l[2], a1h[2], b0l[2], b0h[2], b1l[2], b1h[2];
    if (!LATEV) {
#pragma unroll
    for (int s = 0; s < 2; ++s) { a0l[s] = *(const LAS s16x4*)(vA0 + 32 * s); a0h[s] = *(const LAS s16x4*)(vA0 + 32 * s + 16); a1l[s] = *(const LAS s16x4*)(vA1 + 32 * s); a1h[s] = *(const LAS s16x4*)(vA1 + 32 * s + 16);
                                  b0l[s] = *(const LAS s16x4*)(vB0 + 32 * s); b0h[s] = *(const LAS s16x4*)(vB0 + 32 * s + 16); b1l[s] = *(const LAS s16x4*)(vB1 + 32 * s); b1h[s] = *(const LAS s16x4*)(vB1 + 32 * s + 16); }
    }
    if (MASK == 2) {
#pragma unroll
        for (int r = 0; r < 16; ++r) { const int da = miA + crow0(r), db = miB + crow0(r); if ((unsigned)(da + 128) > 256u) sa[r] = NEGBIG; if ((unsigned)(db + 128) > 256u) sb[r] = NEGBIG; }
    }
    if (MASK == 3) {
#pragma unroll
        for (int r = 0; r < 16; ++r) { const bool wa = okA && ((unsigned)(crow0(r) - miA) < 16u), wb = okB && ((unsigned)(crow0(r) - miB) < 16u);
            sa[r] = wa ? sa[r] + tbA[crow0(r)] : NEGBIG; sb[r] = wb ? sb[r] + tbB[crow0(r)] : NEGBIG; }
    }
    float mx = fmaxf(sa[0], sb[0]);
#pragma unroll
    for (int r = 1; r < 16; ++r) mx = fmaxf(mx, fmaxf(sa[r], sb[r]));
    mx = half_max(mx);
    if (__builtin_amdgcn_ballot_w64(mx > m) != 0ull) {
        const float mn = fmaxf(m, mx), alpha = __builtin_amdgcn_exp2f(m - mn); m = mn; l *= alpha;
#pragma unroll
        for (int r = 0; r < 16; ++r) { o0[r] *= alpha; o1[r] *= alpha; }
    }
    float ps = 0.f;
#pragma unroll
    for (int r = 0; r < 16; ++r) { sa[r] = __builtin_amdgcn_exp2f(sa[r] - m); sb[r] = __builtin_amdgcn_exp2f(sb[r] - m); ps += sa[r] + sb[r]; }
    l += ps;
    if (LATEV) { asm volatile("" ::: "memory");
#pragma unroll
    for (int s = 0; s < 2; ++s) { a0l[s] = *(const LAS s16x4*)(vA0 + 32 * s); a0h[s] = *(const LAS s16x4*)(vA0 + 32 * s + 16); a1l[s] = *(const LAS s16x4*)(vA1 + 32 * s); a1h[s] = *(const LAS s16x4*)(vA1 + 32 * s + 16);
                                  b0l[s] = *(const LAS s16x4*)(vB0 + 32 * s); b0h[s] = *(const LAS s16x4*)(vB0 + 32 * s + 16); b1l[s] = *(const LAS s16x4*)(vB1 + 32 * s); b1h[s] = *(const LAS s16x4*)(vB1 + 32 * s + 16); }
    }
    u32x4 pa0, pa1, pb0, pb1;
    pa0.x = pk2(sa[0], sa[1]); pa0.y = pk2(sa[2], sa[3]); pa0.z = pk2(sa[4], sa[5]); pa0.w = pk2(sa[6], sa[7]);
    pa1.x = pk2(sa[8], sa[9]); pa1.y = pk2(sa[10], sa[11]); pa1.z = pk2(sa[12], sa[13]); pa1.w = pk2(sa[14], sa[15]);
    pb0.x = pk2(sb[0], sb[1]); pb0.y = pk2(sb[2], sb[3]); pb0.z = pk2(sb[4], sb[5]); pb0.w = pk2(sb[6], sb[7]);
    pb1.x = pk2(sb[8], sb[9]); pb1.y = pk2(sb[10], sb[11]); pb1.z = pk2(sb[12], sb[13]); pb1.w = pk2(sb[14], sb[15]);
    const bf16x8 qa0 = __builtin_bit_cast(bf16x8, pa0), qa1 = __builtin_bit_cast(bf16x8, pa1), qb0 = __builtin_bit_cast(bf16x8, pb0), qb1 = __builtin_bit_cast(bf16x8, pb1);
#define VF(lo, hi) (bf16x8){lo[0], lo[1], lo[2], lo[3], hi[0], hi[1], hi[2], hi[3]}
    o0 = MFMA32(VF(a0l[0], a0h[0]), qa0, o0); o1 = MFMA32(VF(a1l[0], a1h[0]), qa0, o1);
    o0 = MFMA32(VF(a0l[1], a0h[1]), qa1, o0); o1 = MFMA32(VF(a1l[1], a1h[1]), qa1, o1);
    o0 = MFMA32(VF(b0l[0], b0h[0]), qb0, o0); o1 = MFMA32(VF(b1l[0], b1h[0]), qb0, o1);
    o0 = MFMA32(VF(b0l[1], b0h[1]), qb1, o0); o1 = MFMA32(VF(b1l[1], b1h[1]), qb1, o1);
#undef VF
}
__device__ __forceinline__ int r0_of(int r) { const int v = r - 4; return v < 0 ? 0 : (v > 8 ? 8 : v); }
template <int MODE>
__device__ __forceinline__ void attn_unit(Frame& F, ArgsP args, int layer, int unit, int pm = 0) {
    asm volatile("" : "+s"(args));
    const int tid = opaque_tid(), lane = tid & 63, wave = __builtin_amdgcn_readfirstlane(tid >> 6), q = lane & 31, hh = lane >> 5;
    const bf16_t* Qa = WSP(bf16_t, WS_QA); const bf16_t* Ka = WSP(bf16_t, WS_KA); const bf16_t* VaT = WSP(bf16_t, WS_VAT);
    const bf16_t* Qb = WSP(bf16_t, WS_QB); const bf16_t* Kb = WSP(bf16_t, WS_KB); const bf16_t* VbT = WSP(bf16_t, WS_VBT);
    bf16_t* OC = WSP(bf16_t, WS_OC);
    LAS unsigned char* Ks = F.lds; LAS unsigned char* VTs = F.lds + ATT_VT_OFF;
    LAS float* tab = (LAS float*)(F.lds + TW_OFF);
    constexpr bool isA = (MODE == 0 || MODE == 2);
    int b, head, tokq, kvh;
    int blk = 0, tq0 = 0, seg_lo = 0, NK = 256, rh = 0, ch = 0, qr = 0, qc = 0, qr0w = 0, nblk = 0, klo = 0, nrows = 0, cs_lo = 0;
    if (MODE < 2) { b = unit >> 3; head = unit & 7; tokq = b * 256 + 32 * wave + q; }
    else if (MODE == 2) { b = unit >> 5; const int hp = (unit >> 3) & 3; blk = unit & 7; head = 2 * hp + (wave >> 2); tq0 = 128 * blk + 32 * (wave & 3); tokq = NCTX + b * 1024 + tq0 + q;
        seg_lo = blk == 0 ? 0 : 128 * blk - 128; const int seg_hi = blk == 7 ? 1024 : 128 * blk + 256; NK = seg_hi - seg_lo; }
    else { b = unit >> 5; head = (unit >> 2) & 7; rh = (unit >> 1) & 1; ch = unit & 1; qr0w = 8 * rh + 2 * (wave >> 1); nblk = 2 * ch + (wave & 1); qr = qr0w + (q >> 4); qc = 16 * nblk + (q & 15);
        tokq = NCTX + b * 1024 + qr * 64 + qc; klo = rh ? 4 : 0; nrows = rh ? 12 : 11; cs_lo = ch ? 24 : 0; NK = nrows * 40; }
    kvh = isA ? (head >> 2) : head;
    const int pitchB = (NK + 4) * 2;
    __syncthreads();
    constexpr int NU1 = MODE < 2 ? 4 : (MODE == 2 ? 6 : 8);
    u32x4 rk[NU1]; u32x2 rv[2][NU1]; bf16x8 qf[4]; float rt0 = 0.f, rt1 = 0.f, rsink = 0.f;
    if (MODE == 0) { stage_k_issue<256, NU1>(rk, Ka + (size_t)(b * 256) * 128 + kvh * 64, 256, 0, 128, tid); stage_vt_issue<256, NU1>(rv, VaT + (size_t)((b * 2 + kvh) * 64) * 256, 256, 0, 256, tid); }
    else if (MODE == 1) { stage_k_issue<256, NU1>(rk, Kb + (size_t)(b * 256) * 512 + head * 64, 256, 0, 512, tid); stage_vt_issue<256, NU1>(rv, VbT + (size_t)((b * 8 + head) * 64) * 256, 256, 0, 256, tid); }
    else if (MODE == 2) { stage_k_issue<128, NU1>(rk, Ka + (size_t)(NCTX + b * 1024 + seg_lo) * 128 + kvh * 64, NK, 128, 128, tid);
        stage_vt_issue<128, NU1>(rv, VaT + 524288 + (size_t)((b * 2 + kvh) * 64) * 1024 + seg_lo, NK, 128, 1024, tid); }
    else { stage_k_issue<40, NU1>(rk, Kb + (size_t)(NCTX + b * 1024 + klo * 64 + cs_lo) * 512 + head * 64, NK, 64, 512, tid);
        stage_vt_issue<40, NU1>(rv, VbT + 2097152 + (size_t)((b * 8 + head) * 64) * 1024 + klo * 64 + cs_lo, NK, 64, 1024, tid);
        const float* rp = INP(14) + (size_t)(layer * 8 + head) * 465;
        { const int j0 = tid - 47, j1 = tid + 512 - 47; rt0 = rp[j0 < 0 ? 0 : (j0 > 464 ? 464 : j0)]; rt1 = rp[j1 > 464 ? 464 : j1]; } }
    { const bf16_t* qp = (isA ? Qa : Qb) + (size_t)tokq * 512 + head * 64 + 8 * hh;
#pragma unroll
      for (int st = 0; st < 4; ++st) qf[st] = *(const bf16x8*)(qp + 16 * st); }
    if (isA) rsink = INP(13)[layer * 8 + head];
    if (!(pm & 128)) {
        stage_k_commit<NU1>(rk, Ks, NK, tid); stage_vt_commit<NU1>(rv, VTs, NK, pitchB, tid);
        if (MODE == 3) { const int j0 = tid - 47, j1 = tid + 512 - 47; tab[tid] = (j0 >= 0 && j0 < 465) ? rt0 * LOG2E : 0.f; if (tid + 512 < 640) tab[tid + 512] = (j1 < 465) ? rt1 * LOG2E : 0.f; }
    }
    f32x16 o0, o1;
#pragma unroll
    for (int r = 0; r < 16; ++r) { o0[r] = 0.f; o1[r] = 0.f; }
    float m = MINIT, l = 0.f;
    if (isA) { m = rsink * LOG2E; l = hh == 0 ? 1.f : 0.f; }
    __syncthreads();
    u32x4 ck[4]; u32x2 cv[2][4];
    if (MODE >= 2) { const int bl = b * 2 + layer;
        if (MODE == 2) { stage_k_issue<256, 4>(ck, WSP(bf16_t, WS_CKA) + (size_t)bl * 256 * 128 + kvh * 64, 256, 0, 128, tid); stage_vt_issue<256, 4>(cv, WSP(bf16_t, WS_CVAT) + (size_t)((bl * 2 + kvh) * 64) * 256, 256, 0, 256, tid); }
        else { stage_k_issue<256, 4>(ck, WSP(bf16_t, WS_CKB) + (size_t)bl * 256 * 512 + head * 64, 256, 0, 512, tid); stage_vt_issue<256, 4>(cv, WSP(bf16_t, WS_CVBT) + (size_t)((bl * 8 + head) * 64) * 256, 256, 0, 256, tid); } }
    const LAS unsigned char* kq = Ks + q * ATT_KPITCH + 16 * hh;
    const LAS unsigned char* vq0 = VTs + q * pitchB + 8 * hh;
    const LAS unsigned char* vq1 = vq0 + 32 * pitchB;
    if (pm & 64) {} else
    if (MODE < 2) {
        for (int i = 0; i < 8; i += 2) att_tile2<0>(kq + 32 * i * ATT_KPITCH, vq0 + 64 * i, vq1 + 64 * i, 0, true, tab, kq + 32 * (i + 1) * ATT_KPITCH, vq0 + 64 * (i + 1), vq1 + 64 * (i + 1), 0, true, tab, qf, o0, o1, m, l);
    } else if (MODE == 2) {
        const int slo = tq0 - 128 < 0 ? 0 : tq0 - 128, shi = tq0 + 128 > 992 ? 992 : tq0 + 128;
        int s0 = slo;
        for (; s0 + 32 <= shi; s0 += 64) { const int koff = s0 - seg_lo, mi = s0 - tq0 - q + 4 * hh;
            att_tile2<2>(kq + koff * ATT_KPITCH, vq0 + koff * 2, vq1 + koff * 2, mi, true, tab, kq + (koff + 32) * ATT_KPITCH, vq0 + (koff + 32) * 2, vq1 + (koff + 32) * 2, mi + 32, true, tab, qf, o0, o1, m, l); }
        if (s0 <= shi) { const int koff = s0 - seg_lo;
            att_tile<2>(kq + koff * ATT_KPITCH, vq0 + koff * 2, vq1 + koff * 2, qf, o0, o1, m, l, s0 - tq0 - q + 4 * hh, true, tab, lane); }
    } else {
        const int rlo = r0_of(qr0w), rhi = r0_of(qr0w + 1) + 7; const int cs = nblk == 0 ? 0 : (nblk == 1 ? 8 : (nblk == 2 ? 24 : 32));
        const int r0q = r0_of(qr); int wsq = qc - 8; wsq = wsq < 0 ? 0 : (wsq > 48 ? 48 : wsq);
        const int lo = wsq - cs - 4 * hh;
        int kr = rlo;
        for (; kr + 1 <= rhi; kr += 2) {
            const int koff = (kr - klo) * 40 + (cs - cs_lo); const bool okA = (unsigned)(kr - r0q) < 8u, okB = (unsigned)(kr + 1 - r0q) < 8u;
            const LAS float* tb = tab + (kr - qr + 8) * 31 + (cs + 4 * hh - qc + 15) + 16;
            att_tile2<3>(kq + koff * ATT_KPITCH, vq0 + koff * 2, vq1 + koff * 2, lo, okA, tb, kq + (koff + 40) * ATT_KPITCH, vq0 + (koff + 40) * 2, vq1 + (koff + 40) * 2, lo, okB, tb + 31, qf, o0, o1, m, l);
        }
        if (kr <= rhi) {
            const int koff = (kr - klo) * 40 + (cs - cs_lo); const bool rowok = (unsigned)(kr - r0q) < 8u;
            const LAS float* tb = tab + (kr - qr + 8) * 31 + (cs + 4 * hh - qc + 15) + 16;
            att_tile<3>(kq + koff * ATT_KPITCH, vq0 + koff * 2, vq1 + koff * 2, qf, o0, o1, m, l, lo, rowok, tb, lane);
        }
    }
    if (MODE >= 2 && !(pm & 256)) {
        __syncthreads();
        const int bl = b * 2 + layer; constexpr int pitchC = (256 + 4) * 2;
        if (!(pm & 128)) { stage_k_commit<4>(ck, Ks, 256, tid); stage_vt_commit<4>(cv, VTs, 256, pitchC, tid); }
        __syncthreads();
        const LAS unsigned char* cq0 = VTs + q * pitchC + 8 * hh; const LAS unsigned char* cq1 = cq0 + 32 * pitchC;
        if (!(pm & 64)) for (int i = 0; i < 8; i += 2) att_tile2<0>(kq + 32 * i * ATT_KPITCH, cq0 + 64 * i, cq1 + 64 * i, 0, true, tab, kq + 32 * (i + 1) * ATT_KPITCH, cq0 + 64 * (i + 1), cq1 + 64 * (i + 1), 0, true, tab, qf, o0, o1, m, l);
    }
    const float lt = l + shx(l, 32, lane), inv = 1.0f / lt;
    bf16_t* op = OC + (size_t)tokq * 2048 + (isA ? 0 : 512) + head * 64 + 4 * hh;
#pragma unroll
    for (int g = 0; g < 4; ++g) {
        f32x4 a = {o0[4 * g] * inv, o0[4 * g + 1] * inv, o0[4 * g + 2] * inv, o0[4 * g + 3] * inv};
        f32x4 c = {o1[4 * g] * inv, o1[4 * g + 1] * inv, o1[4 * g + 2] * inv, o1[4 * g + 3] * inv};
        st8(op + 8 * g, pk4(a)); st8(op + 32 + 8 * g, pk4(c));
    }
}

__device__ __forceinline__ void attn_latA_pair(Frame& F, ArgsP args, int layer, int un2) {
    asm volatile("" : "+s"(args));
    const int tid = opaque_tid(), lane = tid & 63, wave = __builtin_amdgcn_readfirstlane(tid >> 6), q = lane & 31, hh = lane >> 5;
    const bf16_t* Qa = WSP(bf16_t, WS_QA); const bf16_t* Ka = WSP(bf16_t, WS_KA); const bf16_t* VaT = WSP(bf16_t, WS_VAT); bf16_t* OC = WSP(bf16_t, WS_OC);
    LAS unsigned char* Ks = F.lds; LAS unsigned char* VTs = F.lds + ATT_VT_OFF; const LAS float* tab = (const LAS float*)(F.lds + TW_OFF);
    const int b = un2 >> 4, kvh = (un2 >> 3) & 1, blk = un2 & 7, bl = b * 2 + layer;
    const int tq0 = 128 * blk + 32 * (wave & 3), tokq = NCTX + b * 1024 + tq0 + q;
    const int seg_lo = blk == 0 ? 0 : 128 * blk - 128, seg_hi = blk == 7 ? 1024 : 128 * blk + 256, NK = seg_hi - seg_lo, pitchB = (NK + 4) * 2;
    __syncthreads();
    u32x4 rk[6]; u32x2 rv[2][6]; bf16x8 qf[2][4]; float rsink[2];
    stage_k_issue<128, 6>(rk, Ka + (size_t)(NCTX + b * 1024 + seg_lo) * 128 + kvh * 64, NK, 128, 128, tid);
    stage_vt_issue<128, 6>(rv, VaT + 524288 + (size_t)((b * 2 + kvh) * 64) * 1024 + seg_lo, NK, 128, 1024, tid);
#pragma unroll
    for (int p = 0; p < 2; ++p) { const int head = 4 * kvh + 2 * p + (wave >> 2); const bf16_t* qp = Qa + (size_t)tokq * 512 + head * 64 + 8 * hh;
#pragma unroll
        for (int st = 0; st < 4; ++st) qf[p][st] = *(const bf16x8*)(qp + 16 * st);
        rsink[p] = INP(13)[layer * 8 + head]; }
    stage_k_commit<6>(rk, Ks, NK, tid); stage_vt_commit<6>(rv, VTs, NK, pitchB, tid);
    f32x16 o0[2], o1[2]; float m[2], l[2];
#pragma unroll
    for (int p = 0; p < 2; ++p) {
#pragma unroll
        for (int r = 0; r < 16; ++r) { o0[p][r] = 0.f; o1[p][r] = 0.f; }
        m[p] = rsink[p] * LOG2E; l[p] = hh == 0 ? 1.f : 0.f; }
    __syncthreads();
    const LAS unsigned char* kq = Ks + q * ATT_KPITCH + 16 * hh;
    {
        const LAS unsigned char* vq0 = VTs + q * pitchB + 8 * hh; const LAS unsigned char* vq1 = vq0 + 32 * pitchB;
        const int slo = tq0 - 128 < 0 ? 0 : tq0 - 128, shi = tq0 + 128 > 992 ? 992 : tq0 + 128;
        int s0 = slo;
        for (; s0 + 32 <= shi; s0 += 64) { const int koff = s0 - seg_lo, mi = s0 - tq0 - q + 4 * hh;
#pragma unroll
            for (int p = 0; p < 2; ++p)
                att_tile2<2, true>(kq + koff * ATT_KPITCH, vq0 + koff * 2, vq1 + koff * 2, mi, true, tab, kq + (koff + 32) * ATT_KPITCH, vq0 + (koff + 32) * 2, vq1 + (koff + 32) * 2, mi + 32, true, tab, qf[p], o0[p], o1[p], m[p], l[p]); }
        if (s0 <= shi) { const int koff = s0 - seg_lo;
#pragma unroll
            for (int p = 0; p < 2; ++p) att_tile<2>(kq + koff * ATT_KPITCH, vq0 + koff * 2, vq1 + koff * 2, qf[p], o0[p], o1[p], m[p], l[p], s0 - tq0 - q + 4 * hh, true, tab, lane); }
    }
    constexpr int pitchC = (256 + 4) * 2;
    { u32x4 ck[4]; u32x2 cv[2][4];
      stage_k_issue<256, 4>(ck, WSP(bf16_t, WS_CKA) + (size_t)bl * 256 * 128 + kvh * 64, 256, 0, 128, tid); stage_vt_issue<256, 4>(cv, WSP(bf16_t, WS_CVAT) + (size_t)((bl * 2 + kvh) * 64) * 256, 256, 0, 256, tid);
      __syncthreads();
      stage_k_commit<4>(ck, Ks, 256, tid); stage_vt_commit<4>(cv, VTs, 256, pitchC, tid); }
    __syncthreads();
    { const LAS unsigned char* cq0 = VTs + q * pitchC + 8 * hh; const LAS unsigned char* cq1 = cq0 + 32 * pitchC;
      for (int i = 0; i < 8; i += 2) {
#pragma unroll
          for (int p = 0; p < 2; ++p)
              att_tile2<0, true>(kq + 32 * i * ATT_KPITCH, cq0 + 64 * i, cq1 + 64 * i, 0, true, tab, kq + 32 * (i + 1) * ATT_KPITCH, cq0 + 64 * (i + 1), cq1 + 64 * (i + 1), 0, true, tab, qf[p], o0[p], o1[p], m[p], l[p]); } }
#pragma unroll
    for (int p = 0; p < 2; ++p) { const int head = 4 * kvh + 2 * p + (wave >> 2);
        const float lt = l[p] + shx(l[p], 32, lane), inv = 1.0f / lt;
        bf16_t* op = OC + (size_t)tokq * 2048 + head * 64 + 4 * hh;
#pragma unroll
        for (int g = 0; g < 4; ++g) {
            f32x4 a = {o0[p][4 * g] * inv, o0[p][4 * g + 1] * inv, o0[p][4 * g + 2] * inv, o0[p][4 * g + 3] * inv};
            f32x4 c = {o1[p][4 * g] * inv, o1[p][4 * g + 1] * inv, o1[p][4 * g + 2] * inv, o1[p][4 * g + 3] * inv};
            st8(op + 8 * g, pk4(a)); st8(op + 32 + 8 * g, pk4(c)); } }
}

struct BranchSched { unsigned A, B; int c, lm;
    __device__ __forceinline__ bool next(int i, pg8::Unit& u) const {
        if (c >= 256 || i >= 4) return false;
        if (lm) (void)pg8::tile_local(0, c, 8, 4, u.pm, u.pn); else pg8::tile_of(c, 64, 4, u.pm, u.pn);
        u.tag = i;
        u.A = A + (unsigned)u.pm * 128u * 2048u * 2u + (unsigned)i * 512u * 2u; u.B = B + (unsigned)i * DM * 512u * 2u + (unsigned)u.pn * 256u * 512u * 2u; return true; } };
struct FourLatSched { unsigned dft, UT; int c;
    __device__ __forceinline__ bool next(int i, pg8::Unit& u) const {
        const int g = c >> 5, j = c & 31; if (j >= 8 || i >= 1) return false;
        const int b = g >> 1, isq = g & 1, mt = j >> 1, nt = j & 1;
        u.pm = (NCTX + b * 1024 + mt * 256) >> 8; u.pn = (1024 + 512 * isq + 256 * nt) >> 8; u.tag = 0;
        u.A = dft + (unsigned)isq * 1024u * 1024u * 2u + (unsigned)mt * 256u * 1024u * 2u; u.B = UT + (2097152u + (unsigned)(b * 512 + nt * 256) * 1024u) * 2u; return true; } };
struct FourCtxSched { unsigned dft, UT; int c;
    __device__ __forceinline__ bool next(int i, pg8::Unit& u) const {
        const int g = c >> 5, j = c & 31; if (j < 8 || j >= 16 || i >= 1) return false;
        const int cc = g * 8 + (j - 8), b = cc >> 2, isq = (cc >> 1) & 1, nt = cc & 1;
        u.pm = b; u.pn = (1024 + 512 * isq + 256 * nt) >> 8; u.tag = 0;
        u.A = dft + (unsigned)isq * 256u * 256u * 2u; u.B = UT + (unsigned)(b * 512 + nt * 256) * 256u * 2u; return true; } };

constexpr int N_PHASES = 2 + 8 * DEPTH;
__global__ void __launch_bounds__(NWAVES * 64, 2) hybrid_fwd(Args args) {
    extern __shared__ __attribute__((aligned(16))) unsigned char lds_raw[];
    Frame F0;
    F0.lds = (LAS unsigned char*)lds_raw;
    F0.lm = 0; F0.G = gridDim.x; { const int bx = blockIdx.x; F0.vcu = (F0.G % 8 == 0) ? (bx % 8) * (F0.G / 8) + bx / 8 : bx; }
    ArgsP ap0 = (ArgsP)__builtin_amdgcn_kernarg_segment_ptr();
    asm volatile("" : "+s"(ap0));
    F0.out = (GAS float*)ap0->out; F0.ws = (GAS unsigned char*)ap0->ws;
    const int tid = threadIdx.x;
    volatile LAS unsigned* MISC = (volatile LAS unsigned*)(F0.lds + MISC_OFF);
    for (int u = tid; u < 256; u += NWAVES * 64) ((LAS unsigned*)(F0.lds + LDSCTL_OFF))[u] = 0u;
    __syncthreads();
    XcdBarrier bar; bar.bar = (unsigned*)(F0.ws + WS_CTL) + CW_BAR; bar.x = 0; bar.st = nullptr;
    if (!MK_PER_PHASE) bar = xcd_barrier_post((unsigned*)(F0.ws + WS_CTL) + CW_BAR, MISC + 8);
    const int lo = ap0->ph_lo, hi = ap0->ph_hi;
    const int bx0 = (int)blockIdx.x;
    for (int pass = 0; pass <= PROBE_TWICE; ++pass) {
    if (pass > 0) xcd_barrier(bar);
    int rep = 0;
    for (int ph = lo; ph < hi; ++ph) {
      {
        Frame F = F0; ArgsP ap = ap0; int bx = bx0;
        asm volatile("" : "+s"(F.ws), "+s"(F.out), "+s"(F.vcu), "+s"(F.G), "+s"(F.lm), "+s"(ap), "+s"(bx));
        const int cu = F.lm ? F.vcu : bx;
        if (ph == 0) { if (!(DIS & 1)) { p0_prologue(F, ap); row_phase(F, ap, 0, 0); } }
        else if (ph == 1) { continue; }
        else {
            const int l = (ph - 2) >> 3, k = (ph - 2) & 7; const int prep = (ph >= PROBE_PH && ph <= PROBE_HI && rep + 1 < PROBE_REP) ? 1 : 0; (void)prep;
            const unsigned wlo = (unsigned)WS_W + (unsigned)l * (unsigned)W_LAYER;
            if (k == 0) {
                pg8::GridSched S{(unsigned)WS_H, wlo + (unsigned)W_IN, 32, DIN / 256, F.G, cu, 256u * DM * 2u, 256u * DM * 2u, F.lm};
                pg8::EpiIn E{F.ws, F.out, l};
#if PROBE_EPI
                if (prep > 0) { pg8::EpiBf16Probe E2{WSP(bf16_t, WS_OC), 2048}; pg8::gemm_phase(F.lds, (const unsigned char*)F.ws, pg8::Dims{DM, DM, DM}, S, E2); } else
#endif
                if (!(DIS & 4)) pg8::gemm_phase(F.lds, (const unsigned char*)F.ws, pg8::Dims{DM, DM, DM}, S, E);
            } else if (k == 1) {
                pg8::EpiBf16 E{WSP(bf16_t, WS_OC), 2048};
                if (prep == 0 || !(PROBE_SKIP & 1)) { FourLatSched S{(unsigned)WS_DFTL, (unsigned)WS_UT, F.vcu}; if (!(DIS & 8)) pg8::gemm_phase(F.lds, (const unsigned char*)F.ws, pg8::Dims{1024, 1024, 1024}, S, E); }
                if (prep == 0 || !(PROBE_SKIP & 1)) { FourCtxSched S{(unsigned)WS_DFTC, (unsigned)WS_UT, F.vcu}; if (!(DIS & 8)) pg8::gemm_phase(F.lds, (const unsigned char*)F.ws, pg8::Dims{256, 256, 256}, S, E); }
                if (!(DIS & 16) && (prep == 0 || !(PROBE_SKIP & 2))) {
                    const int g = F.vcu >> 5, j = F.vcu & 31, pmk = prep ? PROBE_SKIP : 0;
                    auto ctx = [&](int id) { if (id < 128) attn_unit<0>(F, ap, l, id, pmk); else attn_unit<1>(F, ap, l, id - 128, pmk); };
                    if (j < 8) ctx(g * 32 + j);
                    else if (j < 16) { attn_unit<3>(F, ap, l, g * 16 + (j - 8), pmk); ctx(g * 32 + j); }
                    else if (j < 24) attn_latA_pair(F, ap, l, g * 8 + (j - 16));
                    else { attn_unit<3>(F, ap, l, g * 16 + 8 + (j - 24), pmk); ctx(g * 32 + 16 + 2 * (j - 24)); ctx(g * 32 + 17 + 2 * (j - 24)); }
                }
            } else if (k == 2) {
                BranchSched S{(unsigned)WS_OC, wlo + (unsigned)W_BR, cu, F.lm};
                pg8::EpiBranch E{WSP(bf16_t, WS_G), WSP(bf16_t, WS_MB)};
                if (!(DIS & 32)) pg8::gemm_phase_hm(F.lds, (const unsigned char*)F.ws, pg8::Dims{512, 2048, 512}, S, E);
            } else if (k == 3) {
                pg8::GridSched S{(unsigned)WS_MB, wlo + (unsigned)W_OUT, 64, 4, F.G, cu, 128u * DM * 2u, 256u * DM * 2u, F.lm};
#if FUSED_ROWS
                pg8::EpiRow E{F.ws, F.out, (const float*)(const GAS float*)ap->in[0], (const float*)(const GAS float*)ap->in[1], (const float*)(const GAS float*)ap->in[10], (const float*)(const GAS float*)ap->in[11], F.lds, l, 1};
#else
                pg8::EpiBf16 E{WSP(bf16_t, WS_Y), DM};
#endif
                if (!(DIS & 64)) pg8::gemm_phase_hm(F.lds, (const unsigned char*)F.ws, pg8::Dims{DM, DM, DM}, S, E);
            } else if (k == 4) { if (FUSED_ROWS) continue; if (!(DIS & 2)) row_phase(F, ap, l, 1); }
            else if (k == 5) {
                pg8::GridSched S{(unsigned)WS_H, wlo + (unsigned)W_F1, 32, DFF2 / 256, F.G, cu, 256u * DM * 2u, 256u * DM * 2u, F.lm};
                pg8::EpiSwiGLU E{WSP(bf16_t, WS_AB)};
                if (!(DIS & 128)) pg8::gemm_phase(F.lds, (const unsigned char*)F.ws, pg8::Dims{DM, DM, DM}, S, E);
            } else if (k == 6) {
                pg8::GridSched S{(unsigned)WS_AB, wlo + (unsigned)W_F2, 64, 4, F.G, cu, 128u * DFF * 2u, 256u * DFF * 2u, F.lm};
#if FUSED_ROWS
                pg8::EpiRow E{F.ws, F.out, (const float*)(const GAS float*)ap->in[0], (const float*)(const GAS float*)ap->in[1], (const float*)(const GAS float*)ap->in[10], (const float*)(const GAS float*)ap->in[11], F.lds, l, 2};
#else
                pg8::EpiBf16 E{WSP(bf16_t, WS_Y), DM};
#endif
                if (!(DIS & 256)) pg8::gemm_phase_hm(F.lds, (const unsigned char*)F.ws, pg8::Dims{DFF, DFF, DFF}, S, E);
            } else { if (FUSED_ROWS) continue; if (!(DIS & 2)) row_phase(F, ap, l, 2); }
        }
      }
        if (ph == PROBE_HI && rep + 1 < PROBE_REP) { ++rep; ph = PROBE_PH - 1; xcd_barrier(bar); continue; }
        if (ph + 1 < hi) {
            const int kk = (ph - 2) & 7;
            if (F0.lm && ph >= 2 && (kk == 2 || kk == 3 || kk == 5 || kk == 6)) xcd_local_barrier(bar);
            else xcd_barrier(bar);
            for (int eb = 0; eb < PROBE_BAR; ++eb) xcd_barrier(bar);
            if (ph == 0 && !MK_PER_PHASE) {
                const int lm = (int)__builtin_amdgcn_readfirstlane(MISC[10]);
                if (lm) { F0.lm = 1; F0.vcu = (int)__builtin_amdgcn_readfirstlane(MISC[12]) * 32 + (int)__builtin_amdgcn_readfirstlane(MISC[11]); }
            }
        }
    }
    }
}

extern "C" void kernel_launch(void* const* d_in, const int* in_sizes, int n_in, void* d_out, int out_size, void* d_ws, size_t ws_size, hipStream_t stream) {
    static int grid = 0;
    if (grid == 0) {
        if (n_in != 19 || out_size != OUT_TOTAL || ws_size < WS_END) { fprintf(stderr, "kernel_launch: unexpected shapes: n_in %d out %d ws %zu\n", n_in, out_size, ws_size); grid = -1; return; }
        int dev = 0, cus = 0, per_cu = 0;
        if (hipGetDevice(&dev) != hipSuccess || hipDeviceGetAttribute(&cus, hipDeviceAttributeMultiprocessorCount, dev) != hipSuccess) { grid = -1; return; }
        if (hipFuncSetAttribute((const void*)hybrid_fwd, hipFuncAttributeMaxDynamicSharedMemorySize, LDS_BYTES) != hipSuccess) { fprintf(stderr, "kernel_launch: hipFuncSetAttribute failed\n"); grid = -1; return; }
        if (hipOccupancyMaxActiveBlocksPerMultiprocessor(&per_cu, (const void*)hybrid_fwd, NWAVES * 64, LDS_BYTES) != hipSuccess || per_cu < 1) { fprintf(stderr, "kernel_launch: occupancy query says %d blocks per CU\n", per_cu); (void)hipGetLastError(); grid = -1; return; }
        grid = cus;
    }
    if (grid < 0) return;
    (void)hipMemsetAsync((char*)d_ws + WS_CTL, 0, CTL_ZERO_BYTES, stream);
    Args a{};
    for (int i = 0; i < 19; ++i) a.in[i] = (const float*)d_in[i];
    a.out = (float*)d_out; a.ws = (unsigned char*)d_ws;
#if MK_PER_PHASE
    for (int ph = 0; ph < N_PHASES; ++ph) { a.ph_lo = ph; a.ph_hi = ph + 1; hipLaunchKernelGGL(hybrid_fwd, dim3(grid), dim3(NWAVES * 64), LDS_BYTES, stream, a); }
#else
    a.ph_lo = 0; a.ph_hi = N_PHASES;
    hipLaunchKernelGGL(hybrid_fwd, dim3(grid), dim3(NWAVES * 64), LDS_BYTES, stream, a);
#endif
}
```

Measured before the change: 875.2 us.

## Rework LDS swizzle, pack gates to u8, widen stores, localize schedules and barriers

Replaces the GEMM LDS staging layout with a row-XOR swizzle, stores sigmoid gates as 8-bit quantized values that are prefetched before the branch-merge GEMM main loop, and widens epilogue stores to 16 bytes using permlane swaps. It also remaps tile and attention unit assignment to be XCD-local, relaxes several grid barriers to local or pair barriers, and defers part of the layer-0 weight preparation into idle CUs during GEMM phases. The intent is less LDS bank conflict, less gate memory traffic, fewer global store instructions and less cross-XCD synchronization. The risks are the accuracy cost of 8-bit gate quantization and correctness of the relaxed barriers.

```diff
diff --git a/kernel.hip b/kernel.hip
--- a/kernel.hip
+++ b/kernel.hip
@@ -66,12 +66,13 @@
 constexpr size_t W_IN = 0, W_BR = 11 * MiB + 512 * 1024, W_OUT = W_BR + 4 * MiB, W_F1 = W_OUT + 2 * MiB, W_F2 = W_F1 + 11 * MiB;
 constexpr size_t WS_H = 80 * MiB;
 constexpr size_t WS_QA = 96 * MiB, WS_KA = 104 * MiB, WS_VAT = 106 * MiB, WS_QB = 108 * MiB, WS_KB = 116 * MiB, WS_VBT = 124 * MiB, WS_UT = 132 * MiB;
-constexpr size_t WS_MB = 96 * MiB;
-constexpr size_t WS_G = 140 * MiB;
+constexpr size_t WS_MB = 240 * MiB;
+constexpr size_t WS_G = 184 * MiB;
+constexpr int GPITCH = 3072;
 constexpr size_t WS_AB = 140 * MiB;
-constexpr size_t WS_OC = 188 * MiB;
-constexpr size_t WS_Y = 188 * MiB;
-constexpr size_t WS_END = 220 * MiB;
+constexpr size_t WS_OC = 208 * MiB;
+constexpr size_t WS_Y = 208 * MiB;
+constexpr size_t WS_END = 256 * MiB;
 static_assert(W_F2 + 5 * MiB + 512 * 1024 == W_LAYER, "weight map");
 constexpr size_t WS_XS = 1 * MiB + 512 * 1024;
 constexpr int CW_XCNT = 8192;
@@ -95,6 +96,22 @@
 __device__ __forceinline__ float bf2f(unsigned short b) { return __builtin_bit_cast(float, (unsigned)b << 16); }
 __device__ __forceinline__ f32x4 ld_bf4(const bf16_t* p) { const u32x2 w = *(const u32x2*)p; f32x4 r; r[0] = __builtin_bit_cast(float, w.x << 16); r[1] = __builtin_bit_cast(float, w.x & 0xffff0000u);
     r[2] = __builtin_bit_cast(float, w.y << 16); r[3] = __builtin_bit_cast(float, w.y & 0xffff0000u); return r; }
+__device__ __forceinline__ unsigned pk_gate4(f32x4 g) { unsigned r = 0;
+    r = __builtin_amdgcn_cvt_pk_u8_f32(g[0] * 256.f - 0.5f, 0, r); r = __builtin_amdgcn_cvt_pk_u8_f32(g[1] * 256.f - 0.5f, 1, r);
+    r = __builtin_amdgcn_cvt_pk_u8_f32(g[2] * 256.f - 0.5f, 2, r); r = __builtin_amdgcn_cvt_pk_u8_f32(g[3] * 256.f - 0.5f, 3, r); return r; }
+__device__ __forceinline__ f32x4 un_gate4(unsigned w) { f32x4 r;
+    r[0] = (float)(w & 0xffu); r[1] = (float)((w >> 8) & 0xffu); r[2] = (float)((w >> 16) & 0xffu); r[3] = (float)(w >> 24);
+    return r * (1.f / 256.f) + (0.5f / 256.f); }
+__device__ __forceinline__ u32x4 pair16(u32x2 a, u32x2 b) { const auto rx = __builtin_amdgcn_permlane16_swap(a.x, b.x, false, false); const auto ry = __builtin_amdgcn_permlane16_swap(a.y, b.y, false, false);
+    u32x4 o; o.x = rx[0]; o.y = ry[0]; o.z = rx[1]; o.w = ry[1]; return o; }
+__device__ __forceinline__ void unpair16(u32x4 o, u32x2& a, u32x2& b) { const auto rx = __builtin_amdgcn_permlane16_swap(o.x, o.z, false, false); const auto ry = __builtin_amdgcn_permlane16_swap(o.y, o.w, false, false);
+    a.x = rx[0]; a.y = ry[0]; b.x = rx[1]; b.y = ry[1]; }
+__device__ __forceinline__ f32x4 bf4_to_f32(u32x2 w) { f32x4 r; r[0] = __builtin_bit_cast(float, w.x << 16); r[1] = __builtin_bit_cast(float, w.x & 0xffff0000u); r[2] = __builtin_bit_cast(float, w.y << 16); r[3] = __builtin_bit_cast(float, w.y & 0xffff0000u); return r; }
+__device__ __forceinline__ u32x4 pair32(u32x2 x, u32x2 y) { const auto rx = __builtin_amdgcn_permlane32_swap(x.x, y.x, false, false); const auto ry = __builtin_amdgcn_permlane32_swap(x.y, y.y, false, false);
+    u32x4 o; o.x = rx[0]; o.y = ry[0]; o.z = rx[1]; o.w = ry[1]; return o; }
+__device__ __forceinline__ int pair16_col(int fq) { return (fq & 1) ? 16 + 4 * (fq - 1) : 4 * fq; }
+__device__ __forceinline__ float fmax_nc(float a, float b) { return __builtin_elementwise_maximum(a, b); }
+typedef float f32x2v __attribute__((ext_vector_type(2)));
 __device__ __forceinline__ float shx(float v, int o, int lane) { return __builtin_bit_cast(float, __builtin_amdgcn_ds_bpermute((lane ^ o) << 2, __builtin_bit_cast(int, v))); }
 __device__ __forceinline__ float wave_sum(float v, int lane) {
 #pragma unroll
@@ -121,7 +138,8 @@
 }
 __device__ __forceinline__ bool tile_local(int i, int c, int mpx, int nN, int& pm, int& pn) {
     const int L = i * 32 + (c & 31); if (L >= mpx * nN) return false;
-    pm = (c >> 5) * mpx + (L & (mpx - 1)); pn = L / mpx; return true; }
+    const int g = c >> 5, i2 = L & (mpx - 1), hf = mpx >> 1;
+    pm = i2 < hf ? g * hf + i2 : 4 * mpx + g * hf + (i2 - hf); pn = L / mpx; return true; }
 struct GridSched {
     unsigned A, B; int nM, nN, G, c; unsigned tA, tB; int lm;
     __device__ __forceinline__ bool next(int i, Unit& u) const {
@@ -138,19 +156,19 @@
     asm volatile("" : "+s"(K), "+s"(lda_), "+s"(ldb_));
     const int nt = K / BK;
     unsigned voffA, voffB;
-    { int R, C; stage_rc(tid * 16, R, C); voffA = (unsigned)(R * lda_ + C) * 2u; voffB = (unsigned)(R * ldb_ + C) * 2u; }
+    { const int b = tid * 16, R = b >> 7, C = (((b >> 4) & 7) ^ (R & 7)) * 8; voffA = (unsigned)(R * lda_ + C) * 2u; voffB = (unsigned)(R * ldb_ + C) * 2u; }
     const unsigned qvoffA = 64u * lda_ * 2u, qvoffB = 64u * ldb_ * 2u;
     constexpr unsigned kstep = BK * 2;
     constexpr int aux_voffA = 0, aux_voffB = 0;
     const unsigned hstepA = (unsigned)HALF * lda_ * 2u, hstepB = (unsigned)HALF * ldb_ * 2u;
     const unsigned ldsw = (unsigned)wid * 1024u;
-    const int aoff = lds_byte(wr * 64 + fr, fq * 8), boff = lds_byte(wc * 32 + fr, fq * 8);
+    const int aoff0 = (wr * 64 + fr) * 128 + ((fq ^ (fr & 7)) << 4), aoff1 = aoff0 ^ 64, boff0 = (wc * 32 + fr) * 128 + ((fq ^ (fr & 7)) << 4), boff1 = boff0 ^ 64;
 #define PG8_SA(b, h) (((b) * 2 + (h)) * HTB)
 #define PG8_SB(b, h) ((4 + (b) * 2 + (h)) * HTB)
 #define PG8_STAGE(bufoff, gbase, voff) do { _Pragma("unroll") for (int _i = 0; _i < 2; ++_i) \
         __builtin_amdgcn_global_load_lds((const unsigned*)((const char*)wsb + (size_t)((gbase) + _i * q##voff) + (voff)), (LAS unsigned*)(lds + (bufoff) + ldsw + _i * 8192), 16, 0, aux_##voff); } while (0)
-#define PG8_LDA(dst, b, h) do { _Pragma("unroll") for (int m = 0; m < 4; ++m) _Pragma("unroll") for (int k = 0; k < 2; ++k) dst[m][k] = *(const LAS bf16x8*)(lds + PG8_SA(b, h) + aoff + m * 2048 + k * 1024); } while (0)
-#define PG8_LDB(dst, b, h) do { _Pragma("unroll") for (int n = 0; n < 2; ++n) _Pragma("unroll") for (int k = 0; k < 2; ++k) dst[n][k] = *(const LAS bf16x8*)(lds + PG8_SB(b, h) + boff + n * 2048 + k * 1024); } while (0)
+#define PG8_LDA(dst, b, h) do { _Pragma("unroll") for (int m = 0; m < 4; ++m) _Pragma("unroll") for (int k = 0; k < 2; ++k) dst[m][k] = *(const LAS bf16x8*)(lds + PG8_SA(b, h) + (k ? aoff1 : aoff0) + m * 2048); } while (0)
+#define PG8_LDB(dst, b, h) do { _Pragma("unroll") for (int n = 0; n < 2; ++n) _Pragma("unroll") for (int k = 0; k < 2; ++k) dst[n][k] = *(const LAS bf16x8*)(lds + PG8_SB(b, h) + (k ? boff1 : boff0) + n * 2048); } while (0)
 #define PG8_MMA(ai, bj, At, Bt) do { __builtin_amdgcn_s_setprio(1); _Pragma("unroll") for (int m = 0; m < 4; ++m) _Pragma("unroll") for (int n = 0; n < 2; ++n) _Pragma("unroll") for (int k = 0; k < 2; ++k) \
         acc[ai][bj][m][n] = __builtin_amdgcn_mfma_f32_16x16x32_bf16(Bt[n][k], At[m][k], acc[ai][bj][m][n], 0, 0, 0); __builtin_amdgcn_s_setprio(0); } while (0)
 #define PG8_WAIT_V(n) asm volatile("s_waitcnt vmcnt(" #n ")" ::: "memory")
@@ -230,19 +248,19 @@
     asm volatile("" : "+s"(K), "+s"(lda_), "+s"(ldb_));
     const int nt = K / BK;
     unsigned voffA, voffB;
-    { int R, C; stage_rc(tid * 16, R, C); voffA = (unsigned)(R * lda_ + C) * 2u; voffB = (unsigned)(R * ldb_ + C) * 2u; }
+    { const int b = tid * 16, R = b >> 7, C = (((b >> 4) & 7) ^ (R & 7)) * 8; voffA = (unsigned)(R * lda_ + C) * 2u; voffB = (unsigned)(R * ldb_ + C) * 2u; }
     const unsigned qvoffA = 64u * lda_ * 2u, qvoffB = 64u * ldb_ * 2u;
     constexpr unsigned kstep = BK * 2;
     constexpr int aux_voffA = 0, aux_voffB = 0;
     const unsigned hstepB = (unsigned)HALF * ldb_ * 2u;
     const unsigned ldsw = (unsigned)wid * 1024u;
-    const int aoff = lds_byte(wr * 64 + fr, fq * 8), boff = lds_byte(wc * 32 + fr, fq * 8);
+    const int aoff0 = (wr * 64 + fr) * 128 + ((fq ^ (fr & 7)) << 4), aoff1 = aoff0 ^ 64, boff0 = (wc * 32 + fr) * 128 + ((fq ^ (fr & 7)) << 4), boff1 = boff0 ^ 64;
     constexpr int SLOT = 3 * HTB;
 #define HM_STAGE(bufoff, gbase, voff) do { _Pragma("unroll") for (int _i = 0; _i < 2; ++_i) \
         __builtin_amdgcn_global_load_lds((const unsigned*)((const char*)wsb + (size_t)((gbase) + _i * q##voff) + (voff)), (LAS unsigned*)(lds + (bufoff) + ldsw + _i * 8192), 16, 0, aux_##voff); } while (0)
 #define HM_STAGE3(so, gb, ga) do { HM_STAGE((so), (gb), voffB); HM_STAGE((so) + HTB, (gb) + hstepB, voffB); HM_STAGE((so) + 2 * HTB, (ga), voffA); } while (0)
-#define HM_LDA(dst, so) do { _Pragma("unroll") for (int m = 0; m < 4; ++m) _Pragma("unroll") for (int k = 0; k < 2; ++k) dst[m][k] = *(const LAS bf16x8*)(lds + (so) + 2 * HTB + aoff + m * 2048 + k * 1024); } while (0)
-#define HM_LDB(dst, so, h) do { _Pragma("unroll") for (int n = 0; n < 2; ++n) _Pragma("unroll") for (int k = 0; k < 2; ++k) dst[n][k] = *(const LAS bf16x8*)(lds + (so) + (h) * HTB + boff + n * 2048 + k * 1024); } while (0)
+#define HM_LDA(dst, so) do { _Pragma("unroll") for (int m = 0; m < 4; ++m) _Pragma("unroll") for (int k = 0; k < 2; ++k) dst[m][k] = *(const LAS bf16x8*)(lds + (so) + 2 * HTB + (k ? aoff1 : aoff0) + m * 2048); } while (0)
+#define HM_LDB(dst, so, h) do { _Pragma("unroll") for (int n = 0; n < 2; ++n) _Pragma("unroll") for (int k = 0; k < 2; ++k) dst[n][k] = *(const LAS bf16x8*)(lds + (so) + (h) * HTB + (k ? boff1 : boff0) + n * 2048); } while (0)
 #define HM_MMA(bj, At, Bt) do { __builtin_amdgcn_s_setprio(1); _Pragma("unroll") for (int m = 0; m < 4; ++m) _Pragma("unroll") for (int n = 0; n < 2; ++n) _Pragma("unroll") for (int k = 0; k < 2; ++k) \
         acc[0][bj][m][n] = __builtin_amdgcn_mfma_f32_16x16x32_bf16(Bt[n][k], At[m][k], acc[0][bj][m][n], 0, 0, 0); __builtin_amdgcn_s_setprio(0); } while (0)
 #define HM_WAIT_V(n) asm volatile("s_waitcnt vmcnt(" #n ")" ::: "memory")
@@ -264,6 +282,8 @@
     if (wr == 1) HM_BAR;
     HM_WAIT_V(0); HM_BAR;
     HM_STAGE3(SLOT, cB + kstep, cA + kstep);
+    typename Epi::Pre pre;
+    if constexpr (Epi::HAS_PRE) { asm volatile("" ::: "memory"); E.pre(pre, cur, wr, wc, fr, fq); asm volatile("" ::: "memory"); }
     HM_BAR;
     int rs = 0;
     for (;;) {
@@ -278,7 +298,8 @@
             rs = rs == 2 ? 0 : rs + 1;
         }
         if (wr == 0) HM_BAR;
-        const bool keep = E.template run<1>(acc, cur, wr, wc, fr, fq);
+        bool keep;
+        if constexpr (Epi::HAS_PRE) keep = E.template run<1>(acc, cur, pre, wr, wc, fr, fq); else keep = E.template run<1>(acc, cur, wr, wc, fr, fq);
         if (!has_next) break;
         if (!keep) {
 #pragma unroll
@@ -304,7 +325,7 @@
 #undef HM_SCHED
 }
 
-struct EpiF32 { float* O; int ldc;
+struct EpiF32 { static constexpr bool HAS_PRE = false; struct Pre {}; float* O; int ldc;
     template <int NAI> __device__ __forceinline__ bool run(f32x4 (&acc)[NAI][2][4][2], const Unit& u, int wr, int wc, int fr, int fq) const {
         const int row0 = u.pm * (HALF * NAI) + wr * 64 + fr, col0 = u.pn * BM + wc * 32 + 4 * fq;
 #pragma unroll
@@ -316,17 +337,15 @@
 #pragma unroll
                     for (int n = 0; n < 2; ++n) st16f(rp + bj * HALF + n * 16, acc[ai][bj][m][n]); }
         return false; } };
-struct EpiBf16 { bf16_t* O; int ldc;
+struct EpiBf16 { static constexpr bool HAS_PRE = false; struct Pre {}; bf16_t* O; int ldc;
     template <int NAI> __device__ __forceinline__ bool run(f32x4 (&acc)[NAI][2][4][2], const Unit& u, int wr, int wc, int fr, int fq) const {
-        const int row0 = u.pm * (HALF * NAI) + wr * 64 + fr, col0 = u.pn * BM + wc * 32 + 4 * fq;
+        const int row0 = u.pm * (HALF * NAI) + wr * 64 + fr, col0 = u.pn * BM + wc * 32 + pair16_col(fq);
 #pragma unroll
         for (int ai = 0; ai < NAI; ++ai)
 #pragma unroll
             for (int m = 0; m < 4; ++m) { bf16_t* rp = O + (size_t)(row0 + ai * HALF + m * 16) * ldc + col0;
 #pragma unroll
-                for (int bj = 0; bj < 2; ++bj)
-#pragma unroll
-                    for (int n = 0; n < 2; ++n) st8(rp + bj * HALF + n * 16, pk4(acc[ai][bj][m][n])); }
+                for (int bj = 0; bj < 2; ++bj) st16u(rp + bj * HALF, pair16(pk4(acc[ai][bj][m][0]), pk4(acc[ai][bj][m][1]))); }
         return false; } };
 struct EpiBf16Probe { bf16_t* O; int ldc;
     template <int NAI> __device__ __forceinline__ bool run(f32x4 (&acc)[2][2][4][2], const Unit& u, int wr, int wc, int fr, int fq) const {
@@ -347,37 +366,53 @@
         for (int ai = 0; ai < 2; ++ai)
 #pragma unroll
             for (int m = 0; m < 4; ++m) { bf16_t* rp = O + (size_t)(row0 + ai * HALF + m * 16) * DFF;
-#pragma unroll
-                for (int bj = 0; bj < 2; ++bj) { const int oc = 16 * (8 * u.pn + 4 * bj + wc) + 4 * fq; const f32x4 gg = acc[ai][bj][m][0], uu = acc[ai][bj][m][1]; f32x4 o;
+                u32x2 ob[2];
+#pragma unroll
+                for (int bj = 0; bj < 2; ++bj) { const f32x4 gg = acc[ai][bj][m][0], uu = acc[ai][bj][m][1]; f32x4 o;
 #pragma unroll
                     for (int i = 0; i < 4; ++i) { const float e = __builtin_amdgcn_exp2f(-gg[i] * LOG2E); o[i] = gg[i] * fast_rcp(1.f + e) * uu[i]; }
-                    st8(rp + oc, pk4(o)); } }
+                    ob[bj] = pk4(o); }
+                st16u(rp + 32 * (4 * u.pn + wc) + pair16_col(fq), pair16(ob[0], ob[1])); }
         return false; } };
-struct EpiBranch { const bf16_t* G; bf16_t* O;
-    template <int NAI> __device__ __forceinline__ bool run(f32x4 (&acc)[NAI][2][4][2], const Unit& u, int wr, int wc, int fr, int fq) const {
+struct EpiBranch { const unsigned char* G; bf16_t* O;
+    static constexpr bool HAS_PRE = true;
+    struct Pre { unsigned g[3][2][4][2]; };
+    __device__ __forceinline__ void pre(Pre& p, const Unit& u, int wr, int wc, int fr, int fq) const {
+        const int row0 = u.pm * HALF + wr * 64 + fr, col0 = u.pn * BM + 64 * wc + 16 * fq;
+#pragma unroll
+        for (int m = 0; m < 4; ++m) { const unsigned char* gp = G + (unsigned)((row0 + m * 16) * GPITCH + col0);
+#pragma unroll
+            for (int q = 0; q < 3; ++q) { const u32x4 w = *(const u32x4*)(gp + q * 1024);
+                p.g[q][0][m][0] = w.x; p.g[q][0][m][1] = w.y; p.g[q][1][m][0] = w.z; p.g[q][1][m][1] = w.w; } } }
+    template <int NAI> __device__ __forceinline__ bool run(f32x4 (&acc)[NAI][2][4][2], const Unit& u, const Pre& p, int wr, int wc, int fr, int fq) const {
+        static_assert(NAI == 1, "branch merge: 128-row tiles");
         const int tag = u.tag; if (tag == 2) return true;
-        const int row0 = u.pm * (HALF * NAI) + wr * 64 + fr, col0 = u.pn * BM + wc * 32 + 4 * fq;
-#pragma unroll
-        for (int ai = 0; ai < NAI; ++ai)
-#pragma unroll
-            for (int m = 0; m < 4; ++m) { const size_t row = (size_t)(row0 + ai * HALF + m * 16); const bf16_t* gp = G + row * 3072 + col0;
-#pragma unroll
-                for (int bj = 0; bj < 2; ++bj)
-#pragma unroll
-                    for (int n = 0; n < 2; ++n) { const int co = bj * HALF + n * 16;
-                        if (tag == 3) { const f32x4 gc = ld_bf4(gp + 2048 + co); st8(O + row * DM + col0 + co, pk4(acc[ai][bj][m][n] * gc)); }
-                        else { const f32x4 g0 = ld_bf4(gp + tag * 1024 + co), g1 = ld_bf4(gp + (tag + 1) * 1024 + co); f32x4 r;
-#pragma unroll
-                            for (int i = 0; i < 4; ++i) r[i] = g0[i] * fast_rcp(g1[i]);
-                            acc[ai][bj][m][n] = acc[ai][bj][m][n] * r; } } }
+        const int row0 = u.pm * HALF + wr * 64 + fr, col0 = u.pn * BM + wc * 32 + 4 * fq;
+#pragma unroll
+        for (int m = 0; m < 4; ++m) { const unsigned row = (unsigned)(row0 + m * 16);
+#pragma unroll
+            for (int bj = 0; bj < 2; ++bj) { u32x2 ob[2];
+#pragma unroll
+                for (int n = 0; n < 2; ++n) {
+                    unsigned w0 = tag == 0 ? p.g[0][bj][m][n] : p.g[1][bj][m][n], w1 = tag == 0 ? p.g[1][bj][m][n] : p.g[2][bj][m][n];
+                    asm volatile("" : "+v"(w0), "+v"(w1));
+                    if (tag == 3) { const f32x4 gc = un_gate4(w1); ob[n] = pk4(acc[0][bj][m][n] * gc); }
+                    else { const f32x4 g0 = un_gate4(w0), g1 = un_gate4(w1); f32x4 r;
+#pragma unroll
+                        for (int i = 0; i < 4; ++i) r[i] = g0[i] * fast_rcp(g1[i]);
+                        acc[0][bj][m][n] = acc[0][bj][m][n] * r; }
+                    __builtin_amdgcn_sched_barrier(0); }
+                if (tag == 3) st16u(O + row * DM + u.pn * BM + wc * 32 + bj * HALF + pair16_col(fq), pair16(ob[0], ob[1])); } }
         return tag != 3; } };
 typedef GAS unsigned gu32_t;
-struct EpiRow { GAS unsigned char* ws; GAS float* out; const float* x0; const float* x1; const float* npre; const float* npost; LAS unsigned char* lds; int l, which;
+struct EpiRow { static constexpr bool HAS_PRE = false; struct Pre {}; GAS unsigned char* ws; GAS float* out; const float* x0; const float* x1; const float* npre; const float* npost; LAS unsigned char* lds; int l, which;
     template <int NAI> __device__ __forceinline__ bool run(f32x4 (&acc)[NAI][2][4][2], const Unit& u, int wr, int wc, int fr, int fq) const {
         static_assert(NAI == 1, "fused row epilogue: 128-row tiles only");
         const int lane = fq * 16 + fr, wid = wr * 4 + wc, tid = wid * 64 + lane;
         unsigned char* const wsg = (unsigned char*)ws; float* const X = (float*)out;
         const float* mod = (const float*)(wsg + WS_MOD); bf16_t* const H = (bf16_t*)(wsg + WS_H);
+        bf16_t* const XR = (bf16_t*)(wsg + (which == 1 ? WS_AB : WS_MB)); const int xrp = which == 1 ? DFF : DM;
+        bf16_t* const XW = (bf16_t*)(wsg + (which == 1 ? WS_MB : WS_AB)); const int xwp = which == 1 ? DM : DFF;
         LAS float* P = (LAS float*)(lds + EXCH_OFF); LAS float* S = P + 512;
         const int pm = u.pm, pn = u.pn, row0 = pm * 128; const int ci = row0 < NCTX ? 0 : 1 + ((row0 - NCTX) >> 10);
         int lh = l, wh = 1; if (which == 2) { lh = l + 1; wh = 0; }
@@ -414,11 +449,14 @@
             f32x4 xv[4][2][2];
 #pragma unroll
             for (int m = 0; m < 4; ++m) { const int row = row0 + wr * 64 + m * 16 + fr;
-                const float* xs = (l == 0 && which == 1) ? (row < NCTX ? x0 + (size_t)row * DM : x1 + (size_t)(row - NCTX) * DM) : X + (size_t)row * DM;
-#pragma unroll
-                for (int bj = 0; bj < 2; ++bj)
-#pragma unroll
-                    for (int n = 0; n < 2; ++n) xv[m][bj][n] = *(const f32x4*)(xs + colw + 128 * bj + 16 * n); }
+                if (l == 0 && which == 1) { const float* xs = row < NCTX ? x0 + (size_t)row * DM : x1 + (size_t)(row - NCTX) * DM;
+#pragma unroll
+                    for (int bj = 0; bj < 2; ++bj)
+#pragma unroll
+                        for (int n = 0; n < 2; ++n) xv[m][bj][n] = *(const f32x4*)(xs + colw + 128 * bj + 16 * n); }
+                else { const bf16_t* xs = XR + (size_t)row * xrp + pn * 256 + wc * 64 + fq * 16;
+#pragma unroll
+                    for (int bj = 0; bj < 2; ++bj) { const u32x4 w = *(const u32x4*)(xs + 8 * bj); u32x2 a, b; a.x = w.x; a.y = w.y; b.x = w.z; b.y = w.w; xv[m][bj][0] = bf4_to_f32(a); xv[m][bj][1] = bf4_to_f32(b); } } }
             const float* gate = mod + (size_t)(l * 5 + ci) * 6144 + (which == 1 ? 2048 : 5120); const float* gpo = npost + (size_t)(l * 2 + (which - 1)) * DM;
             f32x4 gg[2][2];
 #pragma unroll
@@ -429,10 +467,11 @@
 #pragma unroll
             for (int bj = 0; bj < 2; ++bj)
 #pragma unroll
-                for (int n = 0; n < 2; ++n) { const int c0 = colw + 128 * bj + 16 * n;
-#pragma unroll
-                    for (int m = 0; m < 4; ++m) { const int rl = wr * 64 + m * 16 + fr; const float rstd = S[rl];
-                        const f32x4 xn = xv[m][bj][n] + gg[bj][n] * (acc[0][bj][m][n] * rstd); acc[0][bj][m][n] = xn; *(GAS f32x4*)(X + (size_t)(row0 + rl) * DM + c0) = xn; } }
+                for (int m = 0; m < 4; ++m) { const int rl = wr * 64 + m * 16 + fr; const float rstd = S[rl];
+                    const f32x4 xn0 = xv[m][bj][0] + gg[bj][0] * (acc[0][bj][m][0] * rstd), xn1 = xv[m][bj][1] + gg[bj][1] * (acc[0][bj][m][1] * rstd);
+                    acc[0][bj][m][0] = xn0; acc[0][bj][m][1] = xn1;
+                    if (has_h) { const u32x2 a = pk4(xn0), b = pk4(xn1); u32x4 o; o.x = a.x; o.y = a.y; o.z = b.x; o.w = b.y; st16u(XW + (size_t)(row0 + rl) * xwp + pn * 256 + wc * 64 + fq * 16 + 8 * bj, o); }
+                    else { float* xp = X + (size_t)(row0 + rl) * DM + colw + 128 * bj; *(GAS f32x4*)xp = xn0; *(GAS f32x4*)(xp + 16) = xn1; } }
         }
         if (has_h) {
             const float* gpr = npre + (size_t)(lhc * 2 + wh) * DM; const float* mm = mod + (size_t)(lhc * 5 + ci) * 6144 + (wh ? 3072 : 0);
@@ -445,10 +484,9 @@
 #pragma unroll
             for (int bj = 0; bj < 2; ++bj)
 #pragma unroll
-                for (int n = 0; n < 2; ++n) { const int c0 = colw + 128 * bj + 16 * n;
-#pragma unroll
-                    for (int m = 0; m < 4; ++m) { const int rl = wr * 64 + m * 16 + fr; const float rstd = S[rl];
-                        st8(H + (size_t)(row0 + rl) * DM + c0, pk4((acc[0][bj][m][n] * rstd) * gs[bj][n] + sh[bj][n])); } }
+                for (int m = 0; m < 4; ++m) { const int rl = wr * 64 + m * 16 + fr; const float rstd = S[rl];
+                    st16u(H + (size_t)(row0 + rl) * DM + pn * 256 + wc * 32 + 128 * bj + pair16_col(fq),
+                          pair16(pk4((acc[0][bj][m][0] * rstd) * gs[bj][0] + sh[bj][0]), pk4((acc[0][bj][m][1] * rstd) * gs[bj][1] + sh[bj][1]))); }
         }
         return false; } };
 struct EpiIn { GAS unsigned char* ws; GAS float* out; int layer;
@@ -467,50 +505,65 @@
                     if (!lat && fo) __builtin_nontemporal_store(v, (GAS f32x4*)(fo + (unsigned)(((bb * 2 + layer) * 256 + t) * fld + cv))); } } }
     __device__ __forceinline__ void nstore(f32x4 (&acc)[2][2][4][2], int bj, bf16_t* buf, int ld, int cb, float sc, float* fo, int pm, int wr, int wc, int fr, int fq) const {
         const bool lat = pm >= 16;
-#pragma unroll
-        for (int n = 0; n < 2; ++n) { const int col = cb + 32 * wc + 16 * n + 4 * fq;
-#pragma unroll
-            for (int ai = 0; ai < 2; ++ai)
-#pragma unroll
-                for (int m = 0; m < 4; ++m) { int tok = pm * 256 + ai * 128 + wr * 64 + m * 16 + fr; asm volatile("" : "+v"(tok)); const f32x4 v = acc[ai][bj][m][n];
-                    st8(buf + (unsigned)(tok * ld + col), pk4(v * sc));
-                    if (!lat && fo) { const int bb = tok >> 8, t = tok & 255; __builtin_nontemporal_store(v, (GAS f32x4*)(fo + (unsigned)(((bb * 2 + layer) * 256 + t) * ld + col))); } } } }
+        const int colp = cb + 32 * wc + ((fq & 1) ? 16 + 4 * (fq - 1) : 4 * fq);
+#pragma unroll
+        for (int ai = 0; ai < 2; ++ai)
+#pragma unroll
+            for (int m = 0; m < 4; ++m) { int tok = pm * 256 + ai * 128 + wr * 64 + m * 16 + fr; asm volatile("" : "+v"(tok)); const f32x4 v0 = acc[ai][bj][m][0], v1 = acc[ai][bj][m][1];
+                const u32x2 a = pk4(v0 * sc), b = pk4(v1 * sc);
+                const auto rx = __builtin_amdgcn_permlane16_swap(a.x, b.x, false, false); const auto ry = __builtin_amdgcn_permlane16_swap(a.y, b.y, false, false);
+                u32x4 o; o.x = rx[0]; o.y = ry[0]; o.z = rx[1]; o.w = ry[1];
+                st16u(buf + (unsigned)(tok * ld + colp), o);
+                if (!lat && fo) { const int bb = tok >> 8, t = tok & 255; float* fp = fo + (unsigned)(((bb * 2 + layer) * 256 + t) * ld + cb + 32 * wc + 4 * fq);
+                    __builtin_nontemporal_store(v0, (GAS f32x4*)fp); __builtin_nontemporal_store(v1, (GAS f32x4*)(fp + 16)); } } }
     template <int NAI> __device__ __forceinline__ bool run(f32x4 (&acc)[2][2][4][2], const Unit& u, int wr, int wc, int fr, int fq) const {
+        asm volatile("" : "+v"(fr), "+v"(fq));
         unsigned char* const wsg = (unsigned char*)ws; float* const outg = (float*)out;
         bf16_t* const Qa = (bf16_t*)(wsg + WS_QA); bf16_t* const Ka = (bf16_t*)(wsg + WS_KA); bf16_t* const VaT = (bf16_t*)(wsg + WS_VAT); bf16_t* const Qb = (bf16_t*)(wsg + WS_QB);
-        bf16_t* const Kb = (bf16_t*)(wsg + WS_KB); bf16_t* const VbT = (bf16_t*)(wsg + WS_VBT); bf16_t* const UT = (bf16_t*)(wsg + WS_UT); bf16_t* const G = (bf16_t*)(wsg + WS_G);
+        bf16_t* const Kb = (bf16_t*)(wsg + WS_KB); bf16_t* const VbT = (bf16_t*)(wsg + WS_VBT); bf16_t* const UT = (bf16_t*)(wsg + WS_UT); unsigned char* const G = wsg + WS_G;
         const float* const ropec = (const float*)(wsg + WS_ROPEC); const float* const ropes = (const float*)(wsg + WS_ROPES);
         const int pm = u.pm; const bool lat = pm >= 16;
+        if (u.pn >= 11) {
+            const int gcol = ((u.pn - 11) >> 2) * 1024 + ((u.pn - 11) & 3) * 256 + 64 * wc + 16 * fq;
+#pragma unroll
+            for (int ai = 0; ai < 2; ++ai)
+#pragma unroll
+                for (int m = 0; m < 4; ++m) { int tok = pm * 256 + ai * 128 + wr * 64 + m * 16 + fr; asm volatile("" : "+v"(tok)); u32x4 o;
+#pragma unroll
+                    for (int bj = 0; bj < 2; ++bj)
+#pragma unroll
+                        for (int n = 0; n < 2; ++n) { f32x4 g;
+#pragma unroll
+                            for (int i = 0; i < 4; ++i) g[i] = sigmoidf_(acc[ai][bj][m][n][i]);
+                            o[2 * bj + n] = pk_gate4(g); }
+                    st16u(G + (unsigned)(tok * GPITCH + gcol), o); __builtin_amdgcn_sched_barrier(0); }
+            return false;
+        }
 #pragma unroll
         for (int bj = 0; bj < 2; ++bj) {
             const int cb = u.pn * 256 + bj * 128;
             if (cb < 640) {
                 const bool isq = cb < 512; const int head = ((isq ? cb : cb - 512) >> 6) + (wc >> 1); const int dlo = 16 * (wc & 1) + 4 * fq;
 #pragma unroll
-                for (int ai = 0; ai < 2; ++ai)
+                for (int ai = 0; ai < 2; ++ai) {
+                    f32x4 rc[4], rs[4];
+                    if (lat) {
+#pragma unroll
+                        for (int m = 0; m < 4; ++m) { int tok = pm * 256 + ai * 128 + wr * 64 + m * 16 + fr; asm volatile("" : "+v"(tok)); const int t = (tok - NCTX) & 1023;
+                            rc[m] = *(const f32x4*)(ropec + t * 32 + dlo); rs[m] = *(const f32x4*)(ropes + t * 32 + dlo); } }
 #pragma unroll
                     for (int m = 0; m < 4; ++m) { int tok = pm * 256 + ai * 128 + wr * 64 + m * 16 + fr; asm volatile("" : "+v"(tok)); const f32x4 v0 = acc[ai][bj][m][0], v1 = acc[ai][bj][m][1]; f32x4 o0 = v0, o1 = v1;
-                        if (lat) { const int t = (tok - NCTX) & 1023; const f32x4 c = *(const f32x4*)(ropec + t * 32 + dlo), s = *(const f32x4*)(ropes + t * 32 + dlo); o0 = v0 * c - v1 * s; o1 = v0 * s + v1 * c; }
-                        if (isq) { bf16_t* p = Qa + (unsigned)(tok * 512 + head * 64 + dlo); st8(p, pk4(o0 * QSCALE)); st8(p + 32, pk4(o1 * QSCALE)); }
-                        else { bf16_t* p = Ka + (unsigned)(tok * 128 + head * 64 + dlo); st8(p, pk4(o0)); st8(p + 32, pk4(o1));
-                            if (!lat) { const int bb = tok >> 8, t = tok & 255; float* fo = outg + (unsigned)(OUT_NAK + ((bb * 2 + layer) * 256 + t) * 128 + head * 64 + dlo); __builtin_nontemporal_store(o0, (GAS f32x4*)fo); __builtin_nontemporal_store(o1, (GAS f32x4*)(fo + 32)); } } }
+                        if (lat) { const f32x4 c = rc[m], s = rs[m]; o0 = v0 * c - v1 * s; o1 = v0 * s + v1 * c; }
+                        const int dp = 16 * (wc & 1) + ((fq & 1) ? 32 + 4 * (fq - 1) : 4 * fq);
+                        if (isq) { st16u(Qa + (unsigned)(tok * 512 + head * 64 + dp), pair16(pk4(o0 * QSCALE), pk4(o1 * QSCALE))); }
+                        else { st16u(Ka + (unsigned)(tok * 128 + head * 64 + dp), pair16(pk4(o0), pk4(o1)));
+                            if (!lat) { const int bb = tok >> 8, t = tok & 255; float* fo = outg + (unsigned)(OUT_NAK + ((bb * 2 + layer) * 256 + t) * 128 + head * 64 + dlo); __builtin_nontemporal_store(o0, (GAS f32x4*)fo); __builtin_nontemporal_store(o1, (GAS f32x4*)(fo + 32)); } } } }
             }
             else if (cb < 768)  tstore(acc, bj, VaT, 128, cb - 640, outg + OUT_NAV, 128, pm, wr, wc, fr, fq);
             else if (cb < 1280) nstore(acc, bj, Qb, 512, cb - 768, QSCALE, nullptr, pm, wr, wc, fr, fq);
             else if (cb < 1792) nstore(acc, bj, Kb, 512, cb - 1280, 1.f, outg + OUT_NBK, pm, wr, wc, fr, fq);
             else if (cb < 2304) tstore(acc, bj, VbT, 512, cb - 1792, outg + OUT_NBV, 512, pm, wr, wc, fr, fq);
             else if (cb < 2816) tstore(acc, bj, UT, 512, cb - 2304, nullptr, 0, pm, wr, wc, fr, fq);
-            else {
-#pragma unroll
-                for (int n = 0; n < 2; ++n) { const int col = cb - 2816 + 32 * wc + 16 * n + 4 * fq;
-#pragma unroll
-                    for (int ai = 0; ai < 2; ++ai)
-#pragma unroll
-                        for (int m = 0; m < 4; ++m) { int tok = pm * 256 + ai * 128 + wr * 64 + m * 16 + fr; asm volatile("" : "+v"(tok)); const f32x4 v = acc[ai][bj][m][n]; f32x4 o;
-#pragma unroll
-                            for (int i = 0; i < 4; ++i) o[i] = sigmoidf_(v[i]);
-                            st8(G + (unsigned)(tok * 3072 + col), pk4(o)); } }
-            }
         }
         return false; } };
 }
@@ -526,6 +579,10 @@
 #define XCD_BAR_WORDS 3456
 #define XB_LSUB(j)  (3520 + 64 * (j))
 #define XB_LGEN(j)  (4096 + 64 * (j))
+#define XB_PSUB(j)  (4608 + 64 * (j))
+#define XB_PGEN(j)  (5120 + 64 * (j))
+#define XB_PTOP(j)  (5632 + 64 * (j))
+#define XB_PTGEN(j) (5888 + 64 * (j))
 #define XB_SPIN_CAP (1u << 18)
 __device__ __forceinline__ unsigned xb_ld(unsigned* p)              { return __hip_atomic_load(p, __ATOMIC_RELAXED, __HIP_MEMORY_SCOPE_AGENT); }
 __device__ __forceinline__ unsigned xb_add(unsigned* p, unsigned v) { return __hip_atomic_fetch_add(p, v, __ATOMIC_RELAXED, __HIP_MEMORY_SCOPE_AGENT); }
@@ -595,6 +652,28 @@
     __syncthreads();
 }
 
+__device__ __forceinline__ void xcd_pair_barrier(const XcdBarrier& b) {
+    asm volatile("s_waitcnt vmcnt(0)" ::: "memory");
+    __syncthreads();
+    if (threadIdx.x == 0) {
+        unsigned* bar = b.bar; asm volatile("" : "+s"(bar));
+        const unsigned x = b.st[4], pr = x >> 1;
+        __builtin_amdgcn_s_waitcnt(0);
+        asm volatile("buffer_inv sc1" ::: "memory");
+        const unsigned old = xb_add(&bar[XB_PSUB(x)], 1u), gen = old >> 5;
+        if ((old & 31u) == 31u) {
+            __builtin_amdgcn_fence(__ATOMIC_RELEASE, "agent");
+            asm volatile("s_waitcnt vmcnt(0)" ::: "memory");
+            const unsigned og = xb_add(&bar[XB_PTOP(pr)], 1u), tg = og >> 1;
+            if ((og & 1u) == 1u) (void)xb_add(&bar[XB_PTGEN(pr)], 1u);
+            else XB_SPIN(xb_ld(&bar[XB_PTGEN(pr)]) == tg, bar);
+            (void)xb_add(&bar[XB_PGEN(x)], 1u);
+        } else XB_SPIN(xb_ld(&bar[XB_PGEN(x)]) == gen, bar);
+        asm volatile("s_waitcnt vmcnt(0)" ::: "memory");
+    }
+    __syncthreads();
+}
+
 struct Args { const float* in[19]; float* out; unsigned char* ws; int ph_lo, ph_hi; };
 struct Frame {
     LAS unsigned char* lds; int vcu, G, lm;
@@ -606,7 +685,8 @@
 
 __device__ __forceinline__ int rowmap(int mode, int n) {
     if (mode == 1) { if (n < 640) { const int d = n & 63; return (n & ~63) + 32 * ((d & 31) >> 4) + 16 * (d >> 5) + (d & 15); } return n; }
-    if (mode == 2) { const int nn = n >= DFF ? 1 : 0, jj = n - nn * DFF; return 32 * (jj >> 4) + 16 * nn + (jj & 15); }
+    if (mode == 2) { const int nn = n >= DFF ? 1 : 0, jj = n - nn * DFF, q = jj >> 4, pq = (q & ~7) + 4 * (q & 1) + ((q & 7) >> 1);
+        return 32 * pq + 16 * nn + (jj & 15); }
     return n;
 }
 __device__ __forceinline__ void p0_transpose_item(const float* W, int K, int N, bf16_t* WT, int mode, int item, int lane) {
@@ -650,6 +730,38 @@
 #pragma unroll
     for (int i = 0; i < 16; ++i) st2(o + (size_t)(nt * 32 + (i & 3) + 8 * (i >> 2) + 4 * hh) * 512, f2bf(acc[i]));
 }
+constexpr int P0W_I_IN = 32 * (DIN / 64), P0W_I_BR = 16 * 16, P0W_I_OUT = 32 * 16, P0W_I_F1 = 32 * (DFF2 / 64), P0W_I_F2 = (DFF / 32) * 16;
+constexpr int P0W_NIT = P0W_I_IN + 2 * P0W_I_BR + P0W_I_OUT + P0W_I_F1 + P0W_I_F2;
+__device__ __forceinline__ void p0_weight_items(Frame& F, ArgsP args, int lo, int hi, int w, int nw, int lane, bool deep = false) {
+    constexpr int I_IN = P0W_I_IN, I_BR = P0W_I_BR, I_OUT = P0W_I_OUT, I_F1 = P0W_I_F1, NIT = P0W_NIT;
+    auto decode = [&](int it) -> TItem {
+        const int l = it >= NIT ? 1 : 0; int r = it - l * NIT; unsigned char* wl = (unsigned char*)F.ws + WS_W + (size_t)l * W_LAYER; TItem t;
+        if (r < I_IN) { t.W = INP(12) + (size_t)l * DM * DIN; t.K = DM; t.N = DIN; t.WT = (bf16_t*)(wl + W_IN); t.mode = 1; }
+        else if ((r -= I_IN) < I_BR) { t.W = INP(15) + (size_t)(l * 3 + 0) * 512 * DM; t.K = 512; t.N = DM; t.WT = (bf16_t*)(wl + W_BR); t.mode = 0; }
+        else if ((r -= I_BR) < I_BR) { t.W = INP(15) + (size_t)(l * 3 + 1) * 512 * DM; t.K = 512; t.N = DM; t.WT = (bf16_t*)(wl + W_BR) + (size_t)DM * 512; t.mode = 0; }
+        else if ((r -= I_BR) < I_OUT) { t.W = INP(16) + (size_t)l * DM * DM; t.K = DM; t.N = DM; t.WT = (bf16_t*)(wl + W_OUT); t.mode = 0; }
+        else if ((r -= I_OUT) < I_F1) { t.W = INP(17) + (size_t)l * DM * DFF2; t.K = DM; t.N = DFF2; t.WT = (bf16_t*)(wl + W_F1); t.mode = 2; }
+        else { r -= I_F1; t.W = INP(18) + (size_t)l * DFF * DM; t.K = DFF; t.N = DM; t.WT = (bf16_t*)(wl + W_F2); t.mode = 0; }
+        const int nblk = t.N >> 6; t.kb = r / nblk; t.nb = r - t.kb * nblk; return t; };
+    if (deep) {
+        for (int it = lo + w; it < hi; it += 4 * nw) {
+            const bool h1 = it + nw < hi, h2 = it + 2 * nw < hi, h3 = it + 3 * nw < hi;
+            const TItem ta = decode(it), tb = decode(h1 ? it + nw : it), tc = decode(h2 ? it + 2 * nw : it), td = decode(h3 ? it + 3 * nw : it);
+            f32x4 va[8], vb[8], vc[8], vd[8];
+            titem_load(ta, va, lane); if (h1) titem_load(tb, vb, lane); if (h2) titem_load(tc, vc, lane); if (h3) titem_load(td, vd, lane);
+            titem_store(ta, va, lane); if (h1) titem_store(tb, vb, lane); if (h2) titem_store(tc, vc, lane); if (h3) titem_store(td, vd, lane);
+        }
+        return;
+    }
+    for (int it = lo + w; it < hi; it += 2 * nw) {
+        const bool two = it + nw < hi; const TItem ta = decode(it), tb = decode(two ? it + nw : it);
+        f32x4 va[8], vb[8];
+        titem_load(ta, va, lane); if (two) titem_load(tb, vb, lane);
+        titem_store(ta, va, lane); if (two) titem_store(tb, vb, lane);
+    }
+}
+constexpr int P0W_KEEP = 1280;
+constexpr int P0W_DEFER_A = 2048;
 __device__ __forceinline__ void p0_prologue(Frame& F, ArgsP args) {
     asm volatile("" : "+s"(args));
     const int tid = opaque_tid(), lane = tid & 63, wave = __builtin_amdgcn_readfirstlane(tid >> 6);
@@ -693,23 +805,7 @@
         }
     }
     {
-        constexpr int I_IN = 32 * (DIN / 64), I_BR = 16 * 16, I_OUT = 32 * 16, I_F1 = 32 * (DFF2 / 64), I_F2 = (DFF / 32) * 16;
-        constexpr int NIT = I_IN + 2 * I_BR + I_OUT + I_F1 + I_F2;
-        auto decode = [&](int it) -> TItem {
-            const int l = it >= NIT ? 1 : 0; int r = it - l * NIT; unsigned char* wl = (unsigned char*)F.ws + WS_W + (size_t)l * W_LAYER; TItem t;
-            if (r < I_IN) { t.W = INP(12) + (size_t)l * DM * DIN; t.K = DM; t.N = DIN; t.WT = (bf16_t*)(wl + W_IN); t.mode = 1; }
-            else if ((r -= I_IN) < I_BR) { t.W = INP(15) + (size_t)(l * 3 + 0) * 512 * DM; t.K = 512; t.N = DM; t.WT = (bf16_t*)(wl + W_BR); t.mode = 0; }
-            else if ((r -= I_BR) < I_BR) { t.W = INP(15) + (size_t)(l * 3 + 1) * 512 * DM; t.K = 512; t.N = DM; t.WT = (bf16_t*)(wl + W_BR) + (size_t)DM * 512; t.mode = 0; }
-            else if ((r -= I_BR) < I_OUT) { t.W = INP(16) + (size_t)l * DM * DM; t.K = DM; t.N = DM; t.WT = (bf16_t*)(wl + W_OUT); t.mode = 0; }
-            else if ((r -= I_OUT) < I_F1) { t.W = INP(17) + (size_t)l * DM * DFF2; t.K = DM; t.N = DFF2; t.WT = (bf16_t*)(wl + W_F1); t.mode = 2; }
-            else { r -= I_F1; t.W = INP(18) + (size_t)l * DFF * DM; t.K = DFF; t.N = DM; t.WT = (bf16_t*)(wl + W_F2); t.mode = 0; }
-            const int nblk = t.N >> 6; t.kb = r / nblk; t.nb = r - t.kb * nblk; return t; };
-        for (int it = gw; it < 2 * NIT; it += 2 * NGW) {
-            const bool two = it + NGW < 2 * NIT; const TItem ta = decode(it), tb = decode(two ? it + NGW : it);
-            f32x4 va[8], vb[8];
-            titem_load(ta, va, lane); if (two) titem_load(tb, vb, lane);
-            titem_store(ta, va, lane); if (two) titem_store(tb, vb, lane);
-        }
+        p0_weight_items(F, args, 0, P0W_NIT + P0W_KEEP, gw, NGW, lane);
         for (int it = gw; it < 2048; it += NGW) { const int l = it >> 10; p0_fold_item(INP(15) + (size_t)(l * 3 + 2) * 512 * DM, (bf16_t*)((unsigned char*)F.ws + WS_W + (size_t)l * W_LAYER + W_BR), it & 1023, lane); }
     }
     for (int it = gw; it < 128 + 512; it += NGW) {
@@ -838,9 +934,9 @@
     }
     float mx = sc[0];
 #pragma unroll
-    for (int r = 1; r < 16; ++r) mx = fmaxf(mx, sc[r]);
-    mx = fmaxf(mx, shx(mx, 32, lane));
-    const float mn = fmaxf(m, mx), alpha = __builtin_amdgcn_exp2f(m - mn); m = mn;
+    for (int r = 1; r < 16; ++r) mx = fmax_nc(mx, sc[r]);
+    mx = fmax_nc(mx, shx(mx, 32, lane));
+    const float mn = fmax_nc(m, mx), alpha = __builtin_amdgcn_exp2f(m - mn); m = mn;
     float ps = 0.f;
 #pragma unroll
     for (int r = 0; r < 16; ++r) { sc[r] = __builtin_amdgcn_exp2f(sc[r] - mn); ps += sc[r]; }
@@ -856,8 +952,10 @@
     o1 = MFMA32(VF(v1l[0], v1h[0]), pb0, o1); o1 = MFMA32(VF(v1l[1], v1h[1]), pb1, o1);
 #undef VF
 }
-__device__ __forceinline__ float half_max(float v) { const auto rr = __builtin_amdgcn_permlane32_swap(__builtin_bit_cast(unsigned, v), __builtin_bit_cast(unsigned, v), false, false);
-    return fmaxf(__builtin_bit_cast(float, rr[0]), __builtin_bit_cast(float, rr[1])); }
+__device__ __forceinline__ float half_max(float v) { unsigned w = __builtin_bit_cast(unsigned, v); asm volatile("" : "+v"(w));
+    const auto rr = __builtin_amdgcn_permlane32_swap(__builtin_bit_cast(unsigned, v), w, false, false);
+    unsigned x0 = rr[0], x1 = rr[1]; asm volatile("" : "+v"(x0), "+v"(x1));
+    return fmax_nc(__builtin_bit_cast(float, x0), __builtin_bit_cast(float, x1)); }
 template <int MASK, bool LATEV = false>
 __device__ __forceinline__ void att_tile2(const LAS unsigned char* kpA, const LAS unsigned char* vA0, const LAS unsigned char* vA1, int miA, bool okA, const LAS float* tbA,
                                           const LAS unsigned char* kpB, const LAS unsigned char* vB0, const LAS unsigned char* vB1, int miB, bool okB, const LAS float* tbB,
@@ -887,19 +985,21 @@
         for (int r = 0; r < 16; ++r) { const bool wa = okA && ((unsigned)(crow0(r) - miA) < 16u), wb = okB && ((unsigned)(crow0(r) - miB) < 16u);
             sa[r] = wa ? sa[r] + tbA[crow0(r)] : NEGBIG; sb[r] = wb ? sb[r] + tbB[crow0(r)] : NEGBIG; }
     }
-    float mx = fmaxf(sa[0], sb[0]);
-#pragma unroll
-    for (int r = 1; r < 16; ++r) mx = fmaxf(mx, fmaxf(sa[r], sb[r]));
+    float mx = fmax_nc(sa[0], sb[0]);
+#pragma unroll
+    for (int r = 1; r < 16; ++r) mx = fmax_nc(mx, fmax_nc(sa[r], sb[r]));
     mx = half_max(mx);
     if (__builtin_amdgcn_ballot_w64(mx > m) != 0ull) {
-        const float mn = fmaxf(m, mx), alpha = __builtin_amdgcn_exp2f(m - mn); m = mn; l *= alpha;
+        const float mn = fmax_nc(m, mx), alpha = __builtin_amdgcn_exp2f(m - mn); m = mn; l *= alpha;
 #pragma unroll
         for (int r = 0; r < 16; ++r) { o0[r] *= alpha; o1[r] *= alpha; }
     }
-    float ps = 0.f;
-#pragma unroll
-    for (int r = 0; r < 16; ++r) { sa[r] = __builtin_amdgcn_exp2f(sa[r] - m); sb[r] = __builtin_amdgcn_exp2f(sb[r] - m); ps += sa[r] + sb[r]; }
-    l += ps;
+    f32x2v ps2 = {0.f, 0.f}; const f32x2v m2 = {m, m};
+#pragma unroll
+    for (int r = 0; r < 16; r += 2) { f32x2v ta = {sa[r], sa[r + 1]}, tb2 = {sb[r], sb[r + 1]}; ta = ta - m2; tb2 = tb2 - m2;
+        sa[r] = __builtin_amdgcn_exp2f(ta.x); sa[r + 1] = __builtin_amdgcn_exp2f(ta.y); sb[r] = __builtin_amdgcn_exp2f(tb2.x); sb[r + 1] = __builtin_amdgcn_exp2f(tb2.y);
+        ps2 += (f32x2v){sa[r], sa[r + 1]} + (f32x2v){sb[r], sb[r + 1]}; }
+    l += ps2.x + ps2.y;
     if (LATEV) { asm volatile("" ::: "memory");
 #pragma unroll
     for (int s = 0; s < 2; ++s) { a0l[s] = *(const LAS s16x4*)(vA0 + 32 * s); a0h[s] = *(const LAS s16x4*)(vA0 + 32 * s + 16); a1l[s] = *(const LAS s16x4*)(vA1 + 32 * s); a1h[s] = *(const LAS s16x4*)(vA1 + 32 * s + 16);
@@ -1005,12 +1105,15 @@
         if (!(pm & 64)) for (int i = 0; i < 8; i += 2) att_tile2<0>(kq + 32 * i * ATT_KPITCH, cq0 + 64 * i, cq1 + 64 * i, 0, true, tab, kq + 32 * (i + 1) * ATT_KPITCH, cq0 + 64 * (i + 1), cq1 + 64 * (i + 1), 0, true, tab, qf, o0, o1, m, l);
     }
     const float lt = l + shx(l, 32, lane), inv = 1.0f / lt;
-    bf16_t* op = OC + (size_t)tokq * 2048 + (isA ? 0 : 512) + head * 64 + 4 * hh;
-#pragma unroll
-    for (int g = 0; g < 4; ++g) {
-        f32x4 a = {o0[4 * g] * inv, o0[4 * g + 1] * inv, o0[4 * g + 2] * inv, o0[4 * g + 3] * inv};
-        f32x4 c = {o1[4 * g] * inv, o1[4 * g + 1] * inv, o1[4 * g + 2] * inv, o1[4 * g + 3] * inv};
-        st8(op + 8 * g, pk4(a)); st8(op + 32 + 8 * g, pk4(c));
+    bf16_t* op = OC + (size_t)tokq * 2048 + (isA ? 0 : 512) + head * 64 + 8 * hh;
+#pragma unroll
+    for (int k = 0; k < 2; ++k) { u32x2 pa[2], pc[2];
+#pragma unroll
+        for (int e = 0; e < 2; ++e) { const int g = 2 * k + e;
+            f32x4 a = {o0[4 * g] * inv, o0[4 * g + 1] * inv, o0[4 * g + 2] * inv, o0[4 * g + 3] * inv};
+            f32x4 c = {o1[4 * g] * inv, o1[4 * g + 1] * inv, o1[4 * g + 2] * inv, o1[4 * g + 3] * inv};
+            pa[e] = pk4(a); pc[e] = pk4(c); }
+        st16u(op + 16 * k, pair32(pa[0], pa[1])); st16u(op + 32 + 16 * k, pair32(pc[0], pc[1]));
     }
 }
 
@@ -1066,12 +1169,15 @@
 #pragma unroll
     for (int p = 0; p < 2; ++p) { const int head = 4 * kvh + 2 * p + (wave >> 2);
         const float lt = l[p] + shx(l[p], 32, lane), inv = 1.0f / lt;
-        bf16_t* op = OC + (size_t)tokq * 2048 + head * 64 + 4 * hh;
-#pragma unroll
-        for (int g = 0; g < 4; ++g) {
-            f32x4 a = {o0[p][4 * g] * inv, o0[p][4 * g + 1] * inv, o0[p][4 * g + 2] * inv, o0[p][4 * g + 3] * inv};
-            f32x4 c = {o1[p][4 * g] * inv, o1[p][4 * g + 1] * inv, o1[p][4 * g + 2] * inv, o1[p][4 * g + 3] * inv};
-            st8(op + 8 * g, pk4(a)); st8(op + 32 + 8 * g, pk4(c)); } }
+        bf16_t* op = OC + (size_t)tokq * 2048 + head * 64 + 8 * hh;
+#pragma unroll
+        for (int k = 0; k < 2; ++k) { u32x2 pa[2], pc[2];
+#pragma unroll
+            for (int e = 0; e < 2; ++e) { const int g = 2 * k + e;
+                f32x4 a = {o0[p][4 * g] * inv, o0[p][4 * g + 1] * inv, o0[p][4 * g + 2] * inv, o0[p][4 * g + 3] * inv};
+                f32x4 c = {o1[p][4 * g] * inv, o1[p][4 * g + 1] * inv, o1[p][4 * g + 2] * inv, o1[p][4 * g + 3] * inv};
+                pa[e] = pk4(a); pc[e] = pk4(c); }
+            st16u(op + 16 * k, pair32(pa[0], pa[1])); st16u(op + 32 + 16 * k, pair32(pc[0], pc[1])); } }
 }
 
 struct BranchSched { unsigned A, B; int c, lm;
@@ -1080,10 +1186,11 @@
         if (lm) (void)pg8::tile_local(0, c, 8, 4, u.pm, u.pn); else pg8::tile_of(c, 64, 4, u.pm, u.pn);
         u.tag = i;
         u.A = A + (unsigned)u.pm * 128u * 2048u * 2u + (unsigned)i * 512u * 2u; u.B = B + (unsigned)i * DM * 512u * 2u + (unsigned)u.pn * 256u * 512u * 2u; return true; } };
-struct FourLatSched { unsigned dft, UT; int c;
+struct FourLatSched { unsigned dft, UT; int c, lm;
     __device__ __forceinline__ bool next(int i, pg8::Unit& u) const {
         const int g = c >> 5, j = c & 31; if (j >= 8 || i >= 1) return false;
-        const int b = g >> 1, isq = g & 1, mt = j >> 1, nt = j & 1;
+        const int b = g >> 1, nt = j & 1; int isq = g & 1, mt = j >> 1;
+        if (lm) { isq = j >> 2; mt = 2 * (g & 1) + ((j >> 1) & 1); }
         u.pm = (NCTX + b * 1024 + mt * 256) >> 8; u.pn = (1024 + 512 * isq + 256 * nt) >> 8; u.tag = 0;
         u.A = dft + (unsigned)isq * 1024u * 1024u * 2u + (unsigned)mt * 256u * 1024u * 2u; u.B = UT + (2097152u + (unsigned)(b * 512 + nt * 256) * 1024u) * 2u; return true; } };
 struct FourCtxSched { unsigned dft, UT; int c;
@@ -1130,21 +1237,27 @@
                 if (prep > 0) { pg8::EpiBf16Probe E2{WSP(bf16_t, WS_OC), 2048}; pg8::gemm_phase(F.lds, (const unsigned char*)F.ws, pg8::Dims{DM, DM, DM}, S, E2); } else
 #endif
                 if (!(DIS & 4)) pg8::gemm_phase(F.lds, (const unsigned char*)F.ws, pg8::Dims{DM, DM, DM}, S, E);
+                if (l == 0) { pg8::Unit u3;
+                    if (!S.next(2, u3)) { const int rk = F.lm ? (cu >> 5) * 4 + ((cu & 31) - 28) : cu - 224; const int t5 = opaque_tid();
+                        if (rk >= 0 && rk < 32) p0_weight_items(F, ap, P0W_NIT + P0W_KEEP, P0W_NIT + P0W_KEEP + P0W_DEFER_A, rk * NWAVES + __builtin_amdgcn_readfirstlane(t5 >> 6), 32 * NWAVES, t5 & 63, true); } }
             } else if (k == 1) {
                 pg8::EpiBf16 E{WSP(bf16_t, WS_OC), 2048};
-                if (prep == 0 || !(PROBE_SKIP & 1)) { FourLatSched S{(unsigned)WS_DFTL, (unsigned)WS_UT, F.vcu}; if (!(DIS & 8)) pg8::gemm_phase(F.lds, (const unsigned char*)F.ws, pg8::Dims{1024, 1024, 1024}, S, E); }
+                if (prep == 0 || !(PROBE_SKIP & 1)) { FourLatSched S{(unsigned)WS_DFTL, (unsigned)WS_UT, F.vcu, F.lm}; if (!(DIS & 8)) pg8::gemm_phase(F.lds, (const unsigned char*)F.ws, pg8::Dims{1024, 1024, 1024}, S, E); }
                 if (prep == 0 || !(PROBE_SKIP & 1)) { FourCtxSched S{(unsigned)WS_DFTC, (unsigned)WS_UT, F.vcu}; if (!(DIS & 8)) pg8::gemm_phase(F.lds, (const unsigned char*)F.ws, pg8::Dims{256, 256, 256}, S, E); }
                 if (!(DIS & 16) && (prep == 0 || !(PROBE_SKIP & 2))) {
-                    const int g = F.vcu >> 5, j = F.vcu & 31, pmk = prep ? PROBE_SKIP : 0;
+                    const int g = F.vcu >> 5, j = F.vcu & 31, pmk = prep ? PROBE_SKIP : 0, lmd = F.lm;
+                    auto cid = [&](int k) { return lmd ? (k < 16 ? 16 * g + k : 128 + 16 * g + (k - 16)) : g * 32 + k; };
+                    auto lbid = [&](int k) { return lmd ? ((g >> 1) * 32 + (k >> 1) * 4 + (g & 1) * 2 + (k & 1)) : g * 16 + k; };
+                    auto laid = [&](int k) { return lmd ? ((g >> 1) * 16 + (k >> 2) * 8 + 4 * (g & 1) + (k & 3)) : g * 8 + k; };
                     auto ctx = [&](int id) { if (id < 128) attn_unit<0>(F, ap, l, id, pmk); else attn_unit<1>(F, ap, l, id - 128, pmk); };
-                    if (j < 8) ctx(g * 32 + j);
-                    else if (j < 16) { attn_unit<3>(F, ap, l, g * 16 + (j - 8), pmk); ctx(g * 32 + j); }
-                    else if (j < 24) attn_latA_pair(F, ap, l, g * 8 + (j - 16));
-                    else { attn_unit<3>(F, ap, l, g * 16 + 8 + (j - 24), pmk); ctx(g * 32 + 16 + 2 * (j - 24)); ctx(g * 32 + 17 + 2 * (j - 24)); }
+                    if (j < 8) ctx(cid(j));
+                    else if (j < 16) { attn_unit<3>(F, ap, l, lbid(j - 8), pmk); ctx(cid(j)); }
+                    else if (j < 24) attn_latA_pair(F, ap, l, laid(j - 16));
+                    else { attn_unit<3>(F, ap, l, lbid(8 + (j - 24)), pmk); ctx(cid(16 + 2 * (j - 24))); ctx(cid(17 + 2 * (j - 24))); }
                 }
             } else if (k == 2) {
                 BranchSched S{(unsigned)WS_OC, wlo + (unsigned)W_BR, cu, F.lm};
-                pg8::EpiBranch E{WSP(bf16_t, WS_G), WSP(bf16_t, WS_MB)};
+                pg8::EpiBranch E{WSP(unsigned char, WS_G), WSP(bf16_t, WS_MB)};
                 if (!(DIS & 32)) pg8::gemm_phase_hm(F.lds, (const unsigned char*)F.ws, pg8::Dims{512, 2048, 512}, S, E);
             } else if (k == 3) {
                 pg8::GridSched S{(unsigned)WS_MB, wlo + (unsigned)W_OUT, 64, 4, F.G, cu, 128u * DM * 2u, 256u * DM * 2u, F.lm};
@@ -1159,6 +1272,9 @@
                 pg8::GridSched S{(unsigned)WS_H, wlo + (unsigned)W_F1, 32, DFF2 / 256, F.G, cu, 256u * DM * 2u, 256u * DM * 2u, F.lm};
                 pg8::EpiSwiGLU E{WSP(bf16_t, WS_AB)};
                 if (!(DIS & 128)) pg8::gemm_phase(F.lds, (const unsigned char*)F.ws, pg8::Dims{DM, DM, DM}, S, E);
+                if (l == 0) { pg8::Unit u3;
+                    if (!S.next(2, u3)) { const int rk = F.lm ? (cu >> 5) * 8 + ((cu & 31) - 24) : cu - 192; const int t5 = opaque_tid();
+                        if (rk >= 0 && rk < 64) p0_weight_items(F, ap, P0W_NIT + P0W_KEEP + P0W_DEFER_A, 2 * P0W_NIT, rk * NWAVES + __builtin_amdgcn_readfirstlane(t5 >> 6), 64 * NWAVES, t5 & 63, true); } }
             } else if (k == 6) {
                 pg8::GridSched S{(unsigned)WS_AB, wlo + (unsigned)W_F2, 64, 4, F.G, cu, 128u * DFF * 2u, 256u * DFF * 2u, F.lm};
 #if FUSED_ROWS
@@ -1173,7 +1289,8 @@
         if (ph == PROBE_HI && rep + 1 < PROBE_REP) { ++rep; ph = PROBE_PH - 1; xcd_barrier(bar); continue; }
         if (ph + 1 < hi) {
             const int kk = (ph - 2) & 7;
-            if (F0.lm && ph >= 2 && (kk == 2 || kk == 3 || kk == 5 || kk == 6)) xcd_local_barrier(bar);
+            if (F0.lm && ph >= 2 && (kk == 1 || kk == 2 || kk == 3 || kk == 5)) xcd_local_barrier(bar);
+            else if (F0.lm && ph >= 2 && kk == 0) xcd_pair_barrier(bar);
             else xcd_barrier(bar);
             for (int eb = 0; eb < PROBE_BAR; ++eb) xcd_barrier(bar);
             if (ph == 0 && !MK_PER_PHASE) {
```

Measured after the change: 771.7 us. 11.8% less time.
